# Kernel tuning notes

Hardware: AMD Instinct MI355X
Metric: run time of the kernel (lower is better)

The kernel has to match this reference:

```python
"""One inference step of a 4-layer adaLN-conditioned hybrid decoder trunk (Hymba-style parallel head groups).

Each layer has one mixer sub-layer. It applies an adaLN-modulated RMSNorm, then a single combined input projection whose columns are split among three parallel branches:
  A: short gated convolution, y = B * conv3(C * x) * silu(zA)
  B: gated DeltaNet (causal conv4 + SiLU on q/k/v, L2-normalised q/k, per-head decay, chunked delta rule, gated RMSNorm with silu(zB))
  C: dilated sliding-window attention with (window, dilation) head groups (128,1), (512,4), (2048,16) and partial rotary; the groups are combined by their softmax denominators, then multiplied by silu(zC)
The branch outputs are concatenated into a single output projection, followed by an adaLN-gated residual add. A final adaLN-modulated RMSNorm closes the trunk.

Inputs:
  x_prompt (BATCH, SEQ, D_MODEL), x_sample (DEC_BATCH, DEC_SEQ, D_MODEL)
  state_conv_a   (DEPTH, DEC_BATCH, A_CONV-1, A_WIDTH)        last conv-input rows (C*x) of branch A
  state_conv_b   (DEPTH, DEC_BATCH, B_CONV-1, B_QKV)          last pre-conv q/k/v rows of branch B
  state_gdn      (DEPTH, DEC_BATCH, B_HEADS, B_DK, B_DV)      DeltaNet matrix state
  cache_kv_w128  (DEPTH, DEC_BATCH, min(128, PAST_LEN), 2, C_HPG, HEAD_DIM)   rotated k / v rows of the last positions
  cache_kv_w512  (DEPTH, DEC_BATCH, min(512, PAST_LEN), 2, C_HPG, HEAD_DIM)
  cache_kv_w2048 (DEPTH, DEC_BATCH, min(2048, PAST_LEN), 2, C_HPG, HEAD_DIM)
  c_prompt (BATCH, D_MODEL), c_sample (DEC_BATCH, D_MODEL), then the weights.

Output tuple:
  y_prompt (BATCH, SEQ, D_MODEL), y_sample (DEC_BATCH, DEC_SEQ, D_MODEL),
  conv_a_prompt (DEPTH, BATCH, A_CONV-1, A_WIDTH), conv_a_sample (DEPTH, DEC_BATCH, A_CONV-1, A_WIDTH),
  conv_b_prompt (DEPTH, BATCH, B_CONV-1, B_QKV), conv_b_sample (DEPTH, DEC_BATCH, B_CONV-1, B_QKV),
  gdn_prompt (DEPTH, BATCH, B_HEADS, B_DK, B_DV), gdn_sample (DEPTH, DEC_BATCH, B_HEADS, B_DK, B_DV),
  kv128_prompt (DEPTH, BATCH, min(128, SEQ), 2, C_HPG, HEAD_DIM), kv128_sample (DEPTH, DEC_BATCH, DEC_SEQ, 2, C_HPG, HEAD_DIM),
  kv512_prompt (DEPTH, BATCH, min(512, SEQ), ...), kv512_sample (DEPTH, DEC_BATCH, DEC_SEQ, ...),
  kv2048_prompt (DEPTH, BATCH, min(2048, SEQ), ...), kv2048_sample (DEPTH, DEC_BATCH, DEC_SEQ, ...)
The *_sample kv entries are the new rows to append to the window buffers. The conv / gdn sample entries are the updated states.
"""
import math
import jax
import jax.numpy as jnp
from jax import lax

D_MODEL = 1024
BATCH = 8
SEQ = 2048
DEPTH = 4
DEC_BATCH = 128
DEC_SEQ = 4
PAST_LEN = 2048

HEAD_DIM = 64
A_GROUPS = 4
A_WIDTH = A_GROUPS * HEAD_DIM
A_CONV = 3
B_HEADS = 6
B_DK = HEAD_DIM
B_DV = HEAD_DIM
B_WIDTH = B_HEADS * B_DV
B_QKV = 2 * B_HEADS * B_DK + B_WIDTH
B_CONV = 4
GDN_CHUNK = 64
C_PAIRS = ((128, 1), (512, 4), (2048, 16))
C_HPG = 2
C_HEADS = len(C_PAIRS) * C_HPG
C_WIDTH = C_HEADS * HEAD_DIM
ATTN_BLOCK = 128
ROT_DIM = HEAD_DIM // 4
ROPE_THETA = 500000.0
MIX_WIDTH = A_WIDTH + B_WIDTH + C_WIDTH
EPS = 1e-6
NEG = -1e30
IN_SPLITS = (A_WIDTH, A_WIDTH, A_WIDTH, A_WIDTH,
             B_HEADS * B_DK, B_HEADS * B_DK, B_WIDTH, B_WIDTH, B_HEADS, B_HEADS,
             C_WIDTH, C_WIDTH, C_WIDTH, C_WIDTH)
IN_WIDTH = sum(IN_SPLITS)


def rmsnorm(x, w):
    xf = x.astype(jnp.float32)
    y = xf * lax.rsqrt(jnp.mean(xf * xf, axis=-1, keepdims=True) + EPS) * w.astype(jnp.float32)
    return y.astype(x.dtype)


def l2norm(x):
    return x * lax.rsqrt(jnp.sum(x * x, axis=-1, keepdims=True) + 1e-6)


def split_cols(u):
    out, start = [], 0
    for n in IN_SPLITS:
        out.append(u[..., start:start + n])
        start += n
    return out


def partial_rope(x, pos):
    half = ROT_DIM // 2
    inv_freq = ROPE_THETA ** (-jnp.arange(half, dtype=jnp.float32) * (2.0 / ROT_DIM))
    ang = pos.astype(jnp.float32)[:, None] * inv_freq[None, :]
    cos = jnp.cos(ang)[None, :, None, :]
    sin = jnp.sin(ang)[None, :, None, :]
    xf = x.astype(jnp.float32)
    x1, x2, rest = xf[..., :half], xf[..., half:ROT_DIM], xf[..., ROT_DIM:]
    return jnp.concatenate([x1 * cos - x2 * sin, x2 * cos + x1 * sin, rest], axis=-1).astype(x.dtype)


def causal_dwconv(x, buf, w):
    k_w = w.shape[0]
    t = x.shape[1]
    xp = jnp.concatenate([buf.astype(x.dtype), x], axis=1)
    y = xp[:, 0:t] * w[0]
    for j in range(1, k_w):
        y = y + xp[:, j:j + t] * w[j]
    return y, xp[:, -(k_w - 1):]


def gated_delta_rule(q, k, v, g, beta, s0):
    bsz, t, h, dk = k.shape
    dv = v.shape[-1]
    c = min(GDN_CHUNK, t)
    n = -(-t // c)
    pad = n * c - t

    def chunks(a):
        a = jnp.pad(a, [(0, 0), (0, pad)] + [(0, 0)] * (a.ndim - 2))
        a = a.reshape((bsz, n, c) + a.shape[2:])
        return jnp.moveaxis(a, 3, 1)

    qc, kc, vc, gc, bc = chunks(q), chunks(k), chunks(v), chunks(g), chunks(beta)
    gcum = jnp.cumsum(gc, axis=-1)
    tri = jnp.tril(jnp.ones((c, c), bool))
    strict = jnp.tril(jnp.ones((c, c), bool), -1)
    diff = gcum[..., :, None] - gcum[..., None, :]
    decay = jnp.where(tri, jnp.exp(jnp.where(tri, diff, 0.0)), 0.0)
    kb = kc * bc[..., None]
    lmat = jnp.where(strict, jnp.einsum('bhnid,bhnjd->bhnij', kb, kc) * decay, 0.0)
    eye = jnp.eye(c, dtype=jnp.float32)
    tinv = lax.linalg.triangular_solve(lmat + eye, jnp.broadcast_to(eye, lmat.shape),
                                       left_side=True, lower=True)
    u = tinv @ (vc * bc[..., None])
    w = tinv @ (kb * jnp.exp(gcum)[..., None])
    a_intra = jnp.einsum('bhnid,bhnjd->bhnij', qc, kc) * decay

    def step(s, xs):
        q_i, k_i, u_i, w_i, a_i, g_i = xs
        v_new = u_i - w_i @ s
        o = (q_i * jnp.exp(g_i)[..., None]) @ s + a_i @ v_new
        g_last = g_i[..., -1]
        s = s * jnp.exp(g_last)[..., None, None] + jnp.einsum(
            'bhcd,bhce->bhde', k_i * jnp.exp(g_last[..., None] - g_i)[..., None], v_new)
        return s, o

    xs = tuple(jnp.moveaxis(a, 2, 0) for a in (qc, kc, u, w, a_intra, gcum))
    s_fin, o = lax.scan(step, s0.astype(jnp.float32), xs)
    o = o.transpose(1, 0, 3, 2, 4).reshape(bsz, n * c, h, dv)[:, :t]
    return o, s_fin


def dilated_band_attention(q, k, v, dil, taps):
    bsz, t, h, d = q.shape
    ls = t // dil
    nb = -(-ls // ATTN_BLOCK)
    pad = nb * ATTN_BLOCK - ls

    def streams(a):
        a = a.reshape(bsz, ls, dil, h, d).transpose(0, 2, 1, 3, 4)
        a = jnp.pad(a, ((0, 0), (0, 0), (0, pad), (0, 0), (0, 0)))
        return a.reshape(bsz, dil, nb, ATTN_BLOCK, h, d).astype(jnp.float32)

    def with_prev(a):
        prev = jnp.pad(a[:, :, :-1], ((0, 0), (0, 0), (1, 0), (0, 0), (0, 0), (0, 0)))
        return jnp.concatenate([prev, a], axis=3)

    qs = streams(q)
    kk, vv = with_prev(streams(k)), with_prev(streams(v))
    s = jnp.einsum('brnqhd,brnkhd->brnqhk', qs, kk) * (HEAD_DIM ** -0.5)
    qi = jnp.arange(ATTN_BLOCK)[:, None]
    kj = jnp.arange(2 * ATTN_BLOCK)[None, :]
    dist = ATTN_BLOCK + qi - kj
    band = (dist >= 0) & (dist <= taps)
    blk = jnp.arange(nb)[:, None, None]
    valid = band[None] & ((blk > 0) | (kj >= ATTN_BLOCK)[None])
    s = jnp.where(valid[None, None, :, :, None, :], s, NEG)
    m = jnp.max(s, axis=-1, keepdims=True)
    p = jnp.exp(s - m)
    den = jnp.sum(p, axis=-1)
    o = jnp.einsum('brnqhk,brnkhd->brnqhd', p, vv) / den[..., None]
    lse = m[..., 0] + jnp.log(den)
    o = o.reshape(bsz, dil, nb * ATTN_BLOCK, h, d)[:, :, :ls].transpose(0, 2, 1, 3, 4).reshape(bsz, t, h, d)
    lse = lse.reshape(bsz, dil, nb * ATTN_BLOCK, h)[:, :, :ls].transpose(0, 2, 1, 3).reshape(bsz, t, h)
    return o, lse


def dilated_gather_attention(q, k, v, buf, dil, taps):
    bsz, td, h, d = q.shape
    lb = buf.shape[1]
    rel = jnp.arange(td)[:, None] - jnp.arange(taps + 1)[None, :] * dil
    in_new = rel >= 0
    idx_b = lb + rel
    valid = in_new | (idx_b >= 0)
    past = buf[:, jnp.clip(idx_b, 0, lb - 1)]
    ridx = jnp.clip(rel, 0, td - 1)
    sel = in_new[None, :, :, None, None]
    keys = jnp.where(sel, k[:, ridx], past[:, :, :, 0].astype(k.dtype)).astype(jnp.float32)
    vals = jnp.where(sel, v[:, ridx], past[:, :, :, 1].astype(v.dtype)).astype(jnp.float32)
    s = jnp.einsum('bqhd,bqkhd->bqhk', q.astype(jnp.float32), keys) * (HEAD_DIM ** -0.5)
    s = jnp.where(valid[None, :, None, :], s, NEG)
    m = jnp.max(s, axis=-1, keepdims=True)
    p = jnp.exp(s - m)
    den = jnp.sum(p, axis=-1)
    o = jnp.einsum('bqhk,bqkhd->bqhd', p, vals) / den[..., None]
    lse = m[..., 0] + jnp.log(den)
    return o, lse


def mixer_sublayer(hn, pos, buf_a, buf_b, s0, kv_bufs, w_in_l, w_out_l, conv_a_w_l, conv_b_w_l,
                   a_log_l, dt_bias_l, gdn_norm_w_l):
    bsz, t, _ = hn.shape
    u = hn @ w_in_l
    (a_x, a_cg, a_bg, a_z, b_q, b_k, b_v, b_z, b_a, b_b, c_q, c_k, c_v, c_z) = split_cols(u)

    a_conv, buf_a_new = causal_dwconv(a_cg * a_x, buf_a, conv_a_w_l)
    y_a = a_bg * a_conv * jax.nn.silu(a_z)

    qkv, buf_b_new = causal_dwconv(jnp.concatenate([b_q, b_k, b_v], axis=-1), buf_b, conv_b_w_l)
    qkv = jax.nn.silu(qkv).astype(jnp.float32)
    nqk = B_HEADS * B_DK
    gq = l2norm(qkv[..., :nqk].reshape(bsz, t, B_HEADS, B_DK)) * (B_DK ** -0.5)
    gk = l2norm(qkv[..., nqk:2 * nqk].reshape(bsz, t, B_HEADS, B_DK))
    gv = qkv[..., 2 * nqk:].reshape(bsz, t, B_HEADS, B_DV)
    g = -jnp.exp(a_log_l.astype(jnp.float32)) * jax.nn.softplus(
        b_a.astype(jnp.float32) + dt_bias_l.astype(jnp.float32))
    beta = jax.nn.sigmoid(b_b.astype(jnp.float32))
    o_b, s_new = gated_delta_rule(gq, gk, gv, g, beta, s0)
    y_b = rmsnorm(o_b, gdn_norm_w_l).reshape(bsz, t, B_WIDTH).astype(hn.dtype) * jax.nn.silu(b_z)

    cq = partial_rope(c_q.reshape(bsz, t, C_HEADS, HEAD_DIM), pos)
    ck = partial_rope(c_k.reshape(bsz, t, C_HEADS, HEAD_DIM), pos)
    cv = c_v.reshape(bsz, t, C_HEADS, HEAD_DIM)
    outs, lses, kv_new = [], [], []
    for gi, (win, dil) in enumerate(C_PAIRS):
        taps = win // dil
        qg = cq[:, :, gi * C_HPG:(gi + 1) * C_HPG]
        kg = ck[:, :, gi * C_HPG:(gi + 1) * C_HPG]
        vg = cv[:, :, gi * C_HPG:(gi + 1) * C_HPG]
        kv_rows = jnp.stack([kg, vg], axis=2)
        if kv_bufs is None:
            o, lse = dilated_band_attention(qg, kg, vg, dil, taps)
            kv_new.append(kv_rows[:, -min(win, t):])
        else:
            o, lse = dilated_gather_attention(qg, kg, vg, kv_bufs[gi], dil, taps)
            kv_new.append(kv_rows)
        outs.append(o)
        lses.append(lse)
    alpha = jax.nn.softmax(jnp.stack(lses, axis=2), axis=2)
    o_c = (jnp.stack(outs, axis=2) * alpha[..., None]).reshape(bsz, t, C_WIDTH).astype(hn.dtype)
    y_c = o_c * jax.nn.silu(c_z)

    mix = jnp.concatenate([y_a, y_b, y_c], axis=-1)
    return mix @ w_out_l, buf_a_new, buf_b_new, s_new, kv_new


def trunk(x, c, pos, conv_a_state, conv_b_state, gdn_state, kv_caches, w_in, w_out, w_ada, b_ada,
          norm_w, conv_a_w, conv_b_w, a_log, dt_bias, gdn_norm_w, final_norm_w, w_ada_final, b_ada_final):
    bsz = x.shape[0]
    new_a, new_b, new_g = [], [], []
    new_kv = [[] for _ in C_PAIRS]
    for l in range(DEPTH):
        if conv_a_state is None:
            buf_a = jnp.zeros((bsz, A_CONV - 1, A_WIDTH), x.dtype)
            buf_b = jnp.zeros((bsz, B_CONV - 1, B_QKV), x.dtype)
            s0 = jnp.zeros((bsz, B_HEADS, B_DK, B_DV), jnp.float32)
            kv_bufs = None
        else:
            buf_a = conv_a_state[l]
            buf_b = conv_b_state[l]
            s0 = gdn_state[l]
            kv_bufs = tuple(cc[l] for cc in kv_caches)
        shift, scale, gate = jnp.split(c @ w_ada[l] + b_ada[l], 3, axis=-1)
        hn = rmsnorm(x, norm_w[l]) * (1 + scale[:, None]) + shift[:, None]
        out, buf_a, buf_b, s_new, kv_rows = mixer_sublayer(
            hn, pos, buf_a, buf_b, s0, kv_bufs, w_in[l], w_out[l], conv_a_w[l], conv_b_w[l],
            a_log[l], dt_bias[l], gdn_norm_w[l])
        x = x + (1 + gate[:, None]) * out
        new_a.append(buf_a)
        new_b.append(buf_b)
        new_g.append(s_new)
        for gi in range(len(C_PAIRS)):
            new_kv[gi].append(kv_rows[gi])
    shift, scale = jnp.split(c @ w_ada_final + b_ada_final, 2, axis=-1)
    y = rmsnorm(x, final_norm_w) * (1 + scale[:, None]) + shift[:, None]
    return (y, jnp.stack(new_a), jnp.stack(new_b), jnp.stack(new_g),
            [jnp.stack(r) for r in new_kv])


def setup_inputs(seed: int = 0) -> dict:
    key = jax.random.key(seed)
    ks = jax.random.split(key, 24)
    f32 = jnp.float32

    def nrm(k, shape, s):
        return jax.random.normal(k, shape, f32) * s

    def kv(k, win):
        return nrm(k, (DEPTH, DEC_BATCH, min(win, PAST_LEN), 2, C_HPG, HEAD_DIM), 1.0)

    dt = jnp.exp(jax.random.uniform(ks[18], (DEPTH, B_HEADS), f32, math.log(1e-3), math.log(1e-1)))
    return {
        'x_prompt': nrm(ks[0], (BATCH, SEQ, D_MODEL), 1.0),
        'x_sample': nrm(ks[1], (DEC_BATCH, DEC_SEQ, D_MODEL), 1.0),
        'state_conv_a': nrm(ks[2], (DEPTH, DEC_BATCH, A_CONV - 1, A_WIDTH), 1.0),
        'state_conv_b': nrm(ks[3], (DEPTH, DEC_BATCH, B_CONV - 1, B_QKV), 1.0),
        'state_gdn': nrm(ks[4], (DEPTH, DEC_BATCH, B_HEADS, B_DK, B_DV), 0.1),
        'cache_kv_w128': kv(ks[5], C_PAIRS[0][0]),
        'cache_kv_w512': kv(ks[6], C_PAIRS[1][0]),
        'cache_kv_w2048': kv(ks[7], C_PAIRS[2][0]),
        'c_prompt': nrm(ks[8], (BATCH, D_MODEL), 1.0),
        'c_sample': nrm(ks[9], (DEC_BATCH, D_MODEL), 1.0),
        'w_in': nrm(ks[10], (DEPTH, D_MODEL, IN_WIDTH), D_MODEL ** -0.5),
        'w_out': nrm(ks[11], (DEPTH, MIX_WIDTH, D_MODEL), MIX_WIDTH ** -0.5),
        'w_ada': nrm(ks[12], (DEPTH, D_MODEL, 3 * D_MODEL), 0.1 * D_MODEL ** -0.5),
        'b_ada': nrm(ks[13], (DEPTH, 3 * D_MODEL), 0.01),
        'norm_w': 1.0 + nrm(ks[14], (DEPTH, D_MODEL), 0.02),
        'conv_a_w': nrm(ks[15], (DEPTH, A_CONV, A_WIDTH), A_CONV ** -0.5),
        'conv_b_w': nrm(ks[16], (DEPTH, B_CONV, B_QKV), B_CONV ** -0.5),
        'a_log': jnp.log(jax.random.uniform(ks[17], (DEPTH, B_HEADS), f32, 1.0, 16.0)),
        'dt_bias': dt + jnp.log(-jnp.expm1(-dt)),
        'gdn_norm_w': 1.0 + nrm(ks[19], (DEPTH, B_DV), 0.02),
        'final_norm_w': 1.0 + nrm(ks[20], (D_MODEL,), 0.02),
        'w_ada_final': nrm(ks[21], (D_MODEL, 2 * D_MODEL), 0.1 * D_MODEL ** -0.5),
        'b_ada_final': nrm(ks[22], (2 * D_MODEL,), 0.01),
    }


def reference(x_prompt, x_sample, state_conv_a, state_conv_b, state_gdn, cache_kv_w128, cache_kv_w512,
              cache_kv_w2048, c_prompt, c_sample, w_in, w_out, w_ada, b_ada, norm_w, conv_a_w, conv_b_w,
              a_log, dt_bias, gdn_norm_w, final_norm_w, w_ada_final, b_ada_final):
    pos_p = jnp.arange(x_prompt.shape[1])
    y_prompt, ca_p, cb_p, g_p, kv_p = trunk(
        x_prompt, c_prompt, pos_p, None, None, None, None, w_in, w_out, w_ada, b_ada, norm_w,
        conv_a_w, conv_b_w, a_log, dt_bias, gdn_norm_w, final_norm_w, w_ada_final, b_ada_final)
    pos_s = PAST_LEN + jnp.arange(x_sample.shape[1])
    y_sample, ca_s, cb_s, g_s, kv_s = trunk(
        x_sample, c_sample, pos_s, state_conv_a, state_conv_b, state_gdn,
        (cache_kv_w128, cache_kv_w512, cache_kv_w2048), w_in, w_out, w_ada, b_ada, norm_w,
        conv_a_w, conv_b_w, a_log, dt_bias, gdn_norm_w, final_norm_w, w_ada_final, b_ada_final)
    return (y_prompt, y_sample, ca_p, ca_s, cb_p, cb_s, g_p, g_s,
            kv_p[0], kv_s[0], kv_p[1], kv_s[1], kv_p[2], kv_s[2])
```

## Files before the change

kernel.hip:

```cpp
#include <hip/hip_runtime.h>
#include <cstdio>
#include <cstdint>
namespace pg8 {
#define PG8_LAS __attribute__((address_space(3)))
typedef unsigned short bf16_t;
typedef short bf16x8 __attribute__((ext_vector_type(8)));
typedef float f32x4 __attribute__((ext_vector_type(4)));
typedef unsigned u32x4 __attribute__((ext_vector_type(4)));
constexpr int BM = 256, BK = 64, HALF = 128, HTB = HALF * BK * 2  , STAGE_BYTES = 8 * HTB, NXCD = 8, WGM = 8;

__host__ __device__ __forceinline__ int lds_byte(int r, int c) { const int st = (r >> 4) * 2 + (c >> 5), rr = r & 15, cc = c & 31, ob = rr * 64 + cc * 2; return st * 1024 + (ob ^ (((ob >> 9) & 1) << 5)); }
__host__ __device__ __forceinline__ void stage_rc(int b, int& R, int& C) { const int st = b / 1024, sb = b % 1024, swz = sb ^ (((sb >> 9) & 1) << 5); R = (st >> 1) * 16 + swz / 64; C = (st & 1) * 32 + (swz % 64) / 2; }
__host__ __device__ __forceinline__ int perm32(int rho) { const int n = rho >> 4, i = rho & 15; return 8 * (i >> 2) + 4 * n + (i & 3); }

struct Unit { int pm, pn; };
struct Gemm { const bf16_t* A; const bf16_t* Bt; int M, N, K; };

struct StaticOrder {
    int nM, nN, nwg, G, c;
    __host__ __device__ void init(int M, int N, int G_, int c_) { nM = M / BM; nN = N / BM; nwg = nM * nN; G = G_; c = c_; }
    __host__ __device__ bool next(int i, Unit& u) const {
        const long L = (long)i * G + c; if (L >= nwg) return false;
        int wgid = (int)L; { const int q = nwg / NXCD, r = nwg % NXCD, xcd = wgid % NXCD, off = wgid / NXCD; wgid = (xcd < r ? xcd * (q + 1) : r * (q + 1) + (xcd - r) * q) + off; }
        const int nig = WGM * nN, gid = wgid / nig, fm = gid * WGM, gsz = (nM - fm) < WGM ? (nM - fm) : WGM;
        u.pm = fm + ((wgid % nig) % gsz); u.pn = (wgid % nig) / gsz; return true;
    }
    __device__ __forceinline__ void a_ready(const Unit&) const {}
    __device__ __forceinline__ void done(const Unit&) const {}
};

__device__ __forceinline__ unsigned cvt_pk_bf16(float lo, float hi) { unsigned r; asm volatile("v_cvt_pk_bf16_f32 %0, %1, %2" : "=v"(r) : "v"(lo), "v"(hi)); return r; }
template <class Epi, class Sched, bool ALIGN_EPI = false, bool SP2 = false>
__device__ __forceinline__ void gemm_phase(PG8_LAS unsigned char* lds, const Gemm g, const Sched& S, const Epi& E) {
    int tid_ = threadIdx.x; asm volatile("" : "+v"(tid_));
    const int tid = tid_, wid = __builtin_amdgcn_readfirstlane(tid >> 6), lane = tid & 63, wr = wid >> 2, wc = wid & 3, fr = lane & 15, fq = lane >> 4;
    const int K = g.K, nt = K / BK;
    unsigned voffA[2], voffB[2];
#pragma unroll
    for (int i = 0; i < 2; ++i) { int R, C; stage_rc(tid * 16 + i * 8192, R, C); const int Rb = Epi::PERM ? ((R & ~31) + perm32(R & 31)) : R;
        voffA[i] = (unsigned)(R * K + C) * 2u; voffB[i] = (unsigned)(Rb * K + C) * 2u; }
    const size_t kstep = (size_t)(BK * 2);
    const size_t hstep = (size_t)HALF * K * 2;
    const size_t tstep = 2 * hstep;
    const unsigned ldsw = (unsigned)wid * 1024u;
    const int aoff = lds_byte(wr * 64 + fr, fq * 8), boff = lds_byte(wc * 32 + fr, fq * 8);
#define PG8_SA(b, h) (((b) * 2 + (h)) * HTB)
#define PG8_SB(b, h) ((4 + (b) * 2 + (h)) * HTB)
#define PG8_STAGE(bufoff, gbase, voff) do { _Pragma("unroll") for (int _i = 0; _i < 2; ++_i) \
        __builtin_amdgcn_global_load_lds((const unsigned*)((const char*)(gbase) + (voff)[_i]), (PG8_LAS unsigned*)(lds + (bufoff) + ldsw + _i * 8192), 16, 0, 0); } while (0)
#define PG8_LDA(dst, b, h) do { _Pragma("unroll") for (int m = 0; m < 4; ++m) _Pragma("unroll") for (int k = 0; k < 2; ++k) dst[m][k] = *(const PG8_LAS bf16x8*)(lds + PG8_SA(b, h) + aoff + m * 2048 + k * 1024); } while (0)
#define PG8_LDB(dst, b, h) do { _Pragma("unroll") for (int n = 0; n < 2; ++n) _Pragma("unroll") for (int k = 0; k < 2; ++k) dst[n][k] = *(const PG8_LAS bf16x8*)(lds + PG8_SB(b, h) + boff + n * 2048 + k * 1024); } while (0)
#define PG8_MMA(ai, bj, At, Bt) do { __builtin_amdgcn_s_setprio(1); _Pragma("unroll") for (int m = 0; m < 4; ++m) _Pragma("unroll") for (int n = 0; n < 2; ++n) _Pragma("unroll") for (int k = 0; k < 2; ++k) \
        acc[ai][bj][m][n] = __builtin_amdgcn_mfma_f32_16x16x32_bf16(Bt[n][k], At[m][k], acc[ai][bj][m][n], 0, 0, 0); __builtin_amdgcn_s_setprio(0); } while (0)
#define PG8_WAIT_V(n) asm volatile("s_waitcnt vmcnt(" #n ")" ::: "memory")
#define PG8_WAIT_L(n) asm volatile("s_waitcnt lgkmcnt(" #n ")" ::: "memory")
#define PG8_BAR __builtin_amdgcn_s_barrier()
#define PG8_SCHED __builtin_amdgcn_sched_barrier(0)
    Unit cur, nxt; int ui = 0;
    if (!S.next(0, cur)) return;
    f32x4 acc[2][2][4][2];
#pragma unroll
    for (int a = 0; a < 2; ++a)
#pragma unroll
        for (int b = 0; b < 2; ++b)
#pragma unroll
            for (int m = 0; m < 4; ++m)
#pragma unroll
                for (int n = 0; n < 2; ++n) acc[a][b][m][n] = (f32x4){0.f, 0.f, 0.f, 0.f};
    bf16x8 At[4][2], B0[2][2], B1[2][2];
    const char* cA = (const char*)g.A + (size_t)cur.pm * tstep; const char* cB = (const char*)g.Bt + (size_t)cur.pn * tstep;
    S.a_ready(cur);
    if constexpr (SP2) {
        PG8_STAGE(PG8_SB(0, 0), cB, voffB); PG8_STAGE(PG8_SB(0, 1), cB + hstep, voffB); PG8_STAGE(PG8_SA(0, 0), cA, voffA); PG8_STAGE(PG8_SA(0, 1), cA + hstep, voffA);
        if (wr == 1) PG8_BAR;
        PG8_WAIT_V(2); PG8_BAR;
        PG8_STAGE(PG8_SB(1, 0), cB + kstep, voffB); PG8_STAGE(PG8_SA(1, 0), cA + kstep, voffA); PG8_STAGE(PG8_SB(1, 1), cB + hstep + kstep, voffB);
        PG8_WAIT_V(6); PG8_BAR;
    } else {
        PG8_STAGE(PG8_SB(0, 0), cB, voffB); PG8_STAGE(PG8_SA(0, 0), cA, voffA); PG8_STAGE(PG8_SB(0, 1), cB + hstep, voffB); PG8_STAGE(PG8_SA(0, 1), cA + hstep, voffA);
        if (wr == 1) PG8_BAR;
        PG8_WAIT_V(4); PG8_BAR;
        PG8_STAGE(PG8_SB(1, 0), cB + kstep, voffB); PG8_STAGE(PG8_SA(1, 0), cA + kstep, voffA); PG8_STAGE(PG8_SB(1, 1), cB + hstep + kstep, voffB);
        PG8_WAIT_V(6); PG8_BAR;
    }
    for (;;) {
        const bool has_next = S.next(ui + 1, nxt);
        const char* nA = has_next ? (const char*)g.A + (size_t)nxt.pm * tstep : cA; const char* nB = has_next ? (const char*)g.Bt + (size_t)nxt.pn * tstep : cB;
        for (int t = 0; t < nt; t += 2) {
            const bool last = (t == nt - 2);
            const char* a1 = cA + (size_t)(t + 1) * kstep;
            const char* a2 = last ? nA : cA + (size_t)(t + 2) * kstep; const char* b2 = last ? nB : cB + (size_t)(t + 2) * kstep;
            const char* a3 = a2 + kstep; const char* b3 = b2 + kstep;
            if (last && has_next) S.a_ready(nxt);
            if constexpr (SP2) {
            PG8_LDB(B0, 0, 0); PG8_LDB(B1, 0, 1); PG8_SCHED; PG8_LDA(At, 0, 0); PG8_STAGE(PG8_SA(1, 1), a1 + hstep, voffA);
            PG8_WAIT_V(8); PG8_WAIT_L(0); PG8_BAR; PG8_MMA(0, 0, At, B0); PG8_MMA(0, 1, At, B1); PG8_BAR; PG8_SCHED;
            PG8_LDA(At, 0, 1); PG8_STAGE(PG8_SB(0, 0), b2, voffB); PG8_STAGE(PG8_SB(0, 1), b2 + hstep, voffB); PG8_STAGE(PG8_SA(0, 0), a2, voffA);
            PG8_WAIT_V(8); PG8_WAIT_L(0); PG8_BAR; PG8_MMA(1, 0, At, B0); PG8_MMA(1, 1, At, B1); PG8_BAR; PG8_SCHED;
            PG8_LDB(B0, 1, 0); PG8_LDB(B1, 1, 1); PG8_SCHED; PG8_LDA(At, 1, 0); PG8_STAGE(PG8_SA(0, 1), a2 + hstep, voffA);
            PG8_WAIT_V(8); PG8_WAIT_L(0); PG8_BAR; PG8_MMA(0, 0, At, B0); PG8_MMA(0, 1, At, B1); PG8_BAR; PG8_SCHED;
            PG8_LDA(At, 1, 1); PG8_STAGE(PG8_SB(1, 0), b3, voffB); PG8_STAGE(PG8_SB(1, 1), b3 + hstep, voffB); PG8_STAGE(PG8_SA(1, 0), a3, voffA);
            PG8_WAIT_V(8); PG8_WAIT_L(0); PG8_BAR; PG8_MMA(1, 0, At, B0); PG8_MMA(1, 1, At, B1); PG8_BAR; PG8_SCHED;
            } else {
            PG8_LDB(B0, 0, 0); PG8_SCHED; PG8_LDA(At, 0, 0); PG8_STAGE(PG8_SA(1, 1), a1 + hstep, voffA);
            PG8_WAIT_L(8); PG8_BAR; PG8_WAIT_L(0); PG8_MMA(0, 0, At, B0); PG8_BAR; PG8_SCHED;
            PG8_LDB(B1, 0, 1); PG8_STAGE(PG8_SB(0, 0), b2, voffB);
            PG8_BAR; PG8_WAIT_L(0); PG8_MMA(0, 1, At, B1); PG8_BAR;
            PG8_LDA(At, 0, 1); PG8_STAGE(PG8_SA(0, 0), a2, voffA);
            PG8_BAR; PG8_WAIT_L(0); PG8_MMA(1, 0, At, B0); PG8_BAR; PG8_SCHED;
            PG8_STAGE(PG8_SB(0, 1), b2 + hstep, voffB);
            PG8_WAIT_V(6); PG8_BAR; PG8_MMA(1, 1, At, B1); PG8_BAR;
            PG8_LDB(B0, 1, 0); PG8_SCHED; PG8_LDA(At, 1, 0); PG8_STAGE(PG8_SA(0, 1), a2 + hstep, voffA);
            PG8_WAIT_L(8); PG8_BAR; PG8_WAIT_L(0); PG8_MMA(0, 0, At, B0); PG8_BAR; PG8_SCHED;
            PG8_LDB(B1, 1, 1); PG8_STAGE(PG8_SB(1, 0), b3, voffB);
            PG8_BAR; PG8_WAIT_L(0); PG8_MMA(0, 1, At, B1); PG8_BAR;
            PG8_LDA(At, 1, 1); PG8_STAGE(PG8_SA(1, 0), a3, voffA);
            PG8_BAR; PG8_WAIT_L(0); PG8_MMA(1, 0, At, B0); PG8_BAR; PG8_SCHED;
            PG8_STAGE(PG8_SB(1, 1), b3 + hstep, voffB);
            PG8_WAIT_V(6); PG8_BAR; PG8_MMA(1, 1, At, B1); PG8_BAR;
            }
        }
        if constexpr (ALIGN_EPI) { if (wr == 0) PG8_BAR; }
        if constexpr (!Epi::AFTER_DRAIN) { E(acc, cur, wr, wc, fr, fq); S.done(cur); }
        if (!has_next) break;
#pragma unroll
        for (int a = 0; a < 2; ++a)
#pragma unroll
            for (int b = 0; b < 2; ++b)
#pragma unroll
                for (int m = 0; m < 4; ++m)
#pragma unroll
                    for (int n = 0; n < 2; ++n) acc[a][b][m][n] = (f32x4){0.f, 0.f, 0.f, 0.f};
        cur = nxt; cA = nA; cB = nB; ++ui;
        if constexpr (ALIGN_EPI) { if (wr == 1) PG8_BAR; }
    }
    PG8_WAIT_V(0);
    if constexpr (!ALIGN_EPI) { if (wr == 0) PG8_BAR; }
    PG8_BAR;
    if constexpr (Epi::AFTER_DRAIN) { E.fused(acc, cur, wr, wc, fr, fq, lds, wid, lane); S.done(cur); }
#undef PG8_SA
#undef PG8_SB
#undef PG8_STAGE
#undef PG8_LDA
#undef PG8_LDB
#undef PG8_MMA
#undef PG8_WAIT_V
#undef PG8_WAIT_L
#undef PG8_BAR
#undef PG8_SCHED
}
}
namespace pg8 {
struct EpiU { static constexpr bool PERM = true, AFTER_DRAIN = false; bf16_t* O; int ldc;
    __device__ __forceinline__ void operator()(const f32x4 (&acc)[2][2][4][2], const Unit& u, int wr, int wc, int fr, int fq) const {
        const int row0 = u.pm * BM + wr * 64 + fr, col0 = u.pn * BM + wc * 32 + 8 * fq;
#pragma unroll
        for (int ai = 0; ai < 2; ++ai)
#pragma unroll
            for (int m = 0; m < 4; ++m) { bf16_t* rowp = O + (size_t)(row0 + ai * HALF + m * 16) * ldc + col0;
#pragma unroll
                for (int bj = 0; bj < 2; ++bj) { const f32x4 v0 = acc[ai][bj][m][0], v1 = acc[ai][bj][m][1];
                    u32x4 w; w.x = cvt_pk_bf16(v0[0], v0[1]); w.y = cvt_pk_bf16(v0[2], v0[3]); w.z = cvt_pk_bf16(v1[0], v1[1]); w.w = cvt_pk_bf16(v1[2], v1[3]);
                    *(u32x4*)(rowp + bj * HALF) = w; } }
    }
};
struct EpiMod { static constexpr bool PERM = false, AFTER_DRAIN = false; float* O; const float* b_ada; const float* b_fin;
    __device__ __forceinline__ void operator()(const f32x4 (&acc)[2][2][4][2], const Unit& u, int wr, int wc, int fr, int fq) const {
        const int colt = u.pn * BM; const float* bias = colt < 12288 ? b_ada + colt : b_fin + (colt - 12288);
        const int cl = wc * 32 + 4 * fq;
#pragma unroll
        for (int ai = 0; ai < 2; ++ai)
#pragma unroll
            for (int m = 0; m < 4; ++m) { const int row = ai * HALF + wr * 64 + m * 16 + fr;
                if (row < 136) {
#pragma unroll
                    for (int bj = 0; bj < 2; ++bj)
#pragma unroll
                        for (int n = 0; n < 2; ++n) { const int c = cl + bj * HALF + n * 16; const f32x4 bv = *(const f32x4*)(bias + c);
                            *(f32x4*)(O + (size_t)row * 14336 + colt + c) = acc[ai][bj][m][n] + bv; } } }
    }
};
struct EpiRes { static constexpr bool PERM = false, AFTER_DRAIN = false; const float* base_p; const float* base_s; float* X; const float* gate0;
    __device__ __forceinline__ void operator()(const f32x4 (&acc)[2][2][4][2], const Unit& u, int wr, int wc, int fr, int fq) const {
        const int cl = u.pn * BM + wc * 32 + 4 * fq;
#pragma unroll
        for (int ai = 0; ai < 2; ++ai)
#pragma unroll
            for (int m = 0; m < 4; ++m) { const int row = u.pm * BM + ai * HALF + wr * 64 + m * 16 + fr;
                const float* b = row < 16384 ? base_p + (size_t)row * 1024 : base_s + (size_t)(row - 16384) * 1024;
                const int brow = row < 16384 ? (row >> 11) : 8 + ((row - 16384) >> 2);
                const float* g = gate0 + (size_t)brow * 14336; float* o = X + (size_t)row * 1024;
#pragma unroll
                for (int bj = 0; bj < 2; ++bj)
#pragma unroll
                    for (int n = 0; n < 2; ++n) { const int c = cl + bj * HALF + n * 16; const f32x4 bv = *(const f32x4*)(b + c), gv = *(const f32x4*)(g + c);
                        *(f32x4*)(o + c) = bv + (gv + 1.0f) * acc[ai][bj][m][n]; } }
    }
};
}
using pg8::bf16_t; using pg8::bf16x8; using pg8::f32x4; using pg8::u32x4;
#ifdef HOST_EMU
#define DEVFN static inline
#define DEVMFN inline
#define LDSQ
#define GASQ
#else
#define DEVFN __device__ __forceinline__
#define DEVMFN __device__ __forceinline__
#define LDSQ __attribute__((address_space(3)))
#define GASQ __attribute__((address_space(1)))
#endif
typedef short s16x4 __attribute__((ext_vector_type(4)));
typedef float f32x2 __attribute__((ext_vector_type(2)));
typedef unsigned u32x2 __attribute__((ext_vector_type(2)));

constexpr int D_MODEL = 1024, SEQ = 2048, NBP = 8, NBS = 128, DSEQ = 4, DEPTH = 4;
constexpr int M_P = NBP * SEQ, M_S = NBS * DSEQ, M_T = M_P + M_S;
constexpr int IN_W = 4108, NU = 4096, NBROW = NBP + NBS;
constexpr int NMOD = 4 * 3072 + 2048;
constexpr int UC_AX = 0, UC_ACG = 256, UC_ABG = 512, UC_AZ = 768, UC_BQ = 1024, UC_BK = 1408, UC_BV = 1792, UC_BZ = 2176, UC_CQ = 2560, UC_CK = 2944, UC_CV = 3328, UC_CZ = 3712;
constexpr size_t MiB = 1u << 20;
constexpr size_t WS_CTL = 0, CTL_ZERO_BYTES = 1 * MiB;
constexpr size_t WS_WIN = 2 * MiB;
constexpr size_t WS_WOUT = 34 * MiB;
constexpr size_t WS_WADA = 42 * MiB;
constexpr size_t WS_WAB = 70 * MiB;
constexpr size_t WS_ROPE = 71 * MiB;
constexpr size_t WS_CB = 72 * MiB;
constexpr size_t WS_MOD = 73 * MiB;
constexpr size_t WS_AB = 82 * MiB;
constexpr size_t WS_LSE = 84 * MiB;
constexpr size_t WS_GSC = 86 * MiB;
constexpr size_t WS_X = 96 * MiB;
constexpr size_t WS_HN = 162 * MiB;
constexpr size_t WS_MIX = 196 * MiB;
constexpr size_t WS_OC = 230 * MiB;
constexpr size_t WS_U = 256 * MiB;
constexpr size_t WS_GDN = 400 * MiB;
constexpr size_t GDN_CHUNK_BYTES = 40960;
constexpr size_t WS_END = 480 * MiB;
constexpr size_t O_YP = 0, O_YS = 16777216, O_CAP = 17301504, O_CAS = 17317888, O_CBP = 17580032, O_CBS = 17690624, O_GP = 19460096, O_GS = 20246528,
                 O_K128P = 32829440, O_K128S = 33878016, O_K512P = 34402304, O_K512S = 38596608, O_K2048P = 39120896, O_K2048S = 55898112, O_END = 56422400;

DEVFN float bf_lo(unsigned u) { return __builtin_bit_cast(float, u << 16); }
DEVFN float bf_hi(unsigned u) { return __builtin_bit_cast(float, u & 0xffff0000u); }
DEVFN float bf2f(bf16_t h) { return __builtin_bit_cast(float, (unsigned)h << 16); }
DEVFN unsigned f2bf(float f) { unsigned u = __builtin_bit_cast(unsigned, f); return (u + 0x7fffu + ((u >> 16) & 1u)) >> 16; }
DEVFN unsigned pk2(float lo, float hi) { return f2bf(lo) | (f2bf(hi) << 16); }
DEVFN void unpack8(u32x4 v, float* f) { f[0] = bf_lo(v.x); f[1] = bf_hi(v.x); f[2] = bf_lo(v.y); f[3] = bf_hi(v.y); f[4] = bf_lo(v.z); f[5] = bf_hi(v.z); f[6] = bf_lo(v.w); f[7] = bf_hi(v.w); }
DEVFN u32x4 pack8(const float* f) { u32x4 v; v.x = pk2(f[0], f[1]); v.y = pk2(f[2], f[3]); v.z = pk2(f[4], f[5]); v.w = pk2(f[6], f[7]); return v; }
DEVFN float silu_f(float x) { return x / (1.f + expf(-x)); }
DEVFN float sigmoid_f(float x) { return 1.f / (1.f + expf(-x)); }
DEVFN float softplus_f(float x) { return x > 20.f ? x : log1pf(expf(x)); }

struct Args { const float* in[23]; float* out_; unsigned char* ws_; };
struct Ctx {
    int tid, lane, wave, cu, ncu;
    LDSQ unsigned char* lds;
    const Args* a;
};
#define x_prompt a->in[0]
#define x_sample a->in[1]
#define st_conv_a a->in[2]
#define st_conv_b a->in[3]
#define st_gdn a->in[4]
#define kv128 a->in[5]
#define kv512 a->in[6]
#define kv2048 a->in[7]
#define c_prompt a->in[8]
#define c_sample a->in[9]
#define w_in a->in[10]
#define w_out a->in[11]
#define w_ada a->in[12]
#define b_ada a->in[13]
#define norm_w a->in[14]
#define conv_a_w a->in[15]
#define conv_b_w a->in[16]
#define a_log a->in[17]
#define dt_bias a->in[18]
#define gdn_norm_w a->in[19]
#define final_norm_w a->in[20]
#define w_ada_final a->in[21]
#define b_ada_final a->in[22]
#define outp a->out_
#define wsp a->ws_
constexpr int LDS_QIDX = 131072 + 320 + 64;
constexpr int CW_QUEUE = 32768;
#define WSP(T, off) ((T*)(C.wsp + (off)))
#define LAS __attribute__((address_space(3)))
#define XB_TMO      128
#define XB_XCNT(j)  (256  + 64 * (j))
#define XB_XSUB(j)  (1280 + 64 * (j))
#define XB_XGEN(j)  (2304 + 64 * (j))
#define XB_TOP      3328
#define XB_TOPGEN   3392
#define XCD_BAR_WORDS 3456
#define XB_SPIN_CAP (1u << 18)

__device__ __forceinline__ unsigned xb_ld(unsigned* p)              { return __hip_atomic_load(p, __ATOMIC_RELAXED, __HIP_MEMORY_SCOPE_AGENT); }
__device__ __forceinline__ unsigned xb_add(unsigned* p, unsigned v) { return __hip_atomic_fetch_add(p, v, __ATOMIC_RELAXED, __HIP_MEMORY_SCOPE_AGENT); }
__device__ __forceinline__ unsigned xb_xcc_id() { return (unsigned)__builtin_amdgcn_s_getreg((3 << 11) | 20) & 0xFu; }
#define XB_SPIN(cond, bar) do { unsigned _sp = 0; while (cond) { __builtin_amdgcn_s_sleep(1); \
    if ((++_sp & 255u) == 0u) { if (xb_ld(&(bar)[XB_TMO])) break; if (_sp > XB_SPIN_CAP) { atomicAdd(&(bar)[XB_TMO], 1u); break; } } } } while (0)

struct XcdBarrier {
    unsigned* bar; unsigned x;
    volatile LAS unsigned* st;
};

__device__ __forceinline__ XcdBarrier xcd_barrier_post(unsigned* bar, volatile LAS unsigned* st) {
    XcdBarrier b; b.bar = bar; b.x = xb_xcc_id(); b.st = st;
    if (threadIdx.x == 0) (void)xb_add(&bar[XB_XCNT(b.x)], 1u);
    return b;
}
__device__ __forceinline__ void xcd_barrier_complete(unsigned* bar, unsigned x, unsigned& nloc, unsigned& nx) {
    const unsigned G = gridDim.x * gridDim.y * gridDim.z;
    unsigned sum, cnt, mine, sp = 0u;
    for (;;) {
        sum = 0u; cnt = 0u; mine = 0u;
#pragma unroll
        for (unsigned j = 0; j < 16; ++j) { const unsigned c = xb_ld(&bar[XB_XCNT(j)]); sum += c; cnt += (c > 0u) ? 1u : 0u; mine = (j == x) ? c : mine; }
        if (sum == G) break;
        __builtin_amdgcn_s_sleep(1);
        if ((++sp & 255u) == 0u) { if (xb_ld(&bar[XB_TMO])) break; if (sp > XB_SPIN_CAP) { atomicAdd(&bar[XB_TMO], 1u); break; } }
    }
    nloc = mine > 0u ? mine : 1u; nx = cnt > 0u ? cnt : 1u;
}

__device__ __forceinline__ void xcd_barrier(const XcdBarrier& b) {
    asm volatile("s_waitcnt vmcnt(0)" ::: "memory");
    __syncthreads();
    if (threadIdx.x == 0) {
        unsigned* bar = b.bar;
        __builtin_amdgcn_s_waitcnt(0);
        unsigned nloc = b.st[0], nx = b.st[1];
        if (nloc == 0u) { xcd_barrier_complete(bar, b.x, nloc, nx); b.st[0] = nloc; b.st[1] = nx; }
        const unsigned old = xb_add(&bar[XB_XSUB(b.x)], 1u);
        const unsigned gen = old / nloc;
        if (old + 1u == (gen + 1u) * nloc) {
            __builtin_amdgcn_fence(__ATOMIC_RELEASE, "agent");
            asm volatile("s_waitcnt vmcnt(0)" ::: "memory");
            const unsigned og = xb_add(&bar[XB_TOP], 1u);
            const unsigned tg = og / nx;
            if (og + 1u == (tg + 1u) * nx) xb_add(&bar[XB_TOPGEN], 1u);
            else XB_SPIN(xb_ld(&bar[XB_TOPGEN]) == tg, bar);
            __builtin_amdgcn_fence(__ATOMIC_ACQUIRE, "agent");
            xb_add(&bar[XB_XGEN(b.x)], 1u);
            asm volatile("s_waitcnt vmcnt(0)" ::: "memory");
        } else {
            XB_SPIN(xb_ld(&bar[XB_XGEN(b.x)]) == gen, bar);
            __builtin_amdgcn_fence(__ATOMIC_ACQUIRE, "agent");
            asm volatile("s_waitcnt vmcnt(0)" ::: "memory");
        }
    }
    __syncthreads();
}
#define SYNC() __syncthreads()
#define WAVE_LDS_FENCE() do { asm volatile("s_waitcnt lgkmcnt(0)" ::: "memory"); } while (0)
#define COMPILER_MEM_FENCE() asm volatile("" ::: "memory")
#define FAST_SIN(x) __sinf(x)
#define FAST_COS(x) __cosf(x)
DEVFN f32x4 mfma16(bf16x8 a, bf16x8 b, f32x4 c) { return __builtin_amdgcn_mfma_f32_16x16x32_bf16(a, b, c, 0, 0, 0); }
DEVFN float shfl_xor_f(float v, int m) { return __shfl_xor(v, m); }
DEVFN float shfl_f(float v, int src) { return __shfl(v, src); }
DEVFN float shfl_up_f(float v, int d) { return __shfl_up(v, d); }
DEVFN Ctx relaunder(const Ctx& C0) {
    Ctx C = C0; int tid = C0.tid; asm volatile("" : "+v"(tid)); C.tid = tid; C.lane = tid & 63; C.wave = __builtin_amdgcn_readfirstlane(tid >> 6); return C;
}
DEVFN float FMA_OP(float a, float b, float c) { float r; asm("v_fma_f32 %0, %1, %2, %3" : "=v"(r) : "v"(a), "v"(b), "v"(c)); return r; }
#define QUEUE_PULL(p) __hip_atomic_fetch_add((p), 1u, __ATOMIC_RELAXED, __HIP_MEMORY_SCOPE_AGENT)
DEVFN float wave_sum(float v) {
#pragma unroll
    for (int o = 1; o < 64; o <<= 1) v += shfl_xor_f(v, o);
    return v;
}
DEVFN void p0_transpose_item(const float* W, int N, int nsrc0, bf16_t* WT, int ndst0, int k0, LDSQ float* scr, int lane) {
#pragma unroll 8
    for (int i = 0; i < 32; ++i) { const int kk = 2 * i + (lane >> 5); scr[kk * 33 + (lane & 31)] = W[(size_t)(k0 + kk) * N + nsrc0 + (lane & 31)]; }
    WAVE_LDS_FENCE();
    const int c = lane & 7;
#pragma unroll
    for (int j = 0; j < 4; ++j) { const int n = (lane >> 3) + 8 * j; const LDSQ float* s = scr + (8 * c) * 33 + n;
        u32x4 o; o.x = pk2(s[0 * 33], s[1 * 33]); o.y = pk2(s[2 * 33], s[3 * 33]); o.z = pk2(s[4 * 33], s[5 * 33]); o.w = pk2(s[6 * 33], s[7 * 33]);
        *(u32x4*)(WT + (size_t)(ndst0 + n) * 1024 + k0 + 8 * c) = o; }
    WAVE_LDS_FENCE();
}
DEVFN void phase_p0a(const Ctx& C) {
    LDSQ float* scr = (LDSQ float*)(C.lds + C.wave * 16384);
    const int gw = C.cu * 8 + C.wave, NGW = C.ncu * 8;
    bf16_t* WIN = WSP(bf16_t, WS_WIN); bf16_t* WOUT = WSP(bf16_t, WS_WOUT); bf16_t* WADA = WSP(bf16_t, WS_WADA);
    constexpr int I_IN = 4 * 16 * 128, I_OUT = 4 * 16 * 32, I_ADA = 4 * 16 * 96, I_FIN = 16 * 64;
    for (int it = gw; it < I_IN + I_OUT + I_ADA + I_FIN; it += NGW) {
        int r = it;
        if (r < I_IN) { const int l = r / 2048, rr = r % 2048, kb = rr / 128, nb = rr % 128, nd = 32 * nb, ns = nd < 2560 ? nd : nd + 12;
            p0_transpose_item(C.w_in + (size_t)l * 1024 * IN_W, IN_W, ns, WIN + (size_t)l * 4096 * 1024, nd, 64 * kb, scr, C.lane); continue; }
        r -= I_IN;
        if (r < I_OUT) { const int l = r / 512, rr = r % 512, kb = rr / 32, nb = rr % 32;
            p0_transpose_item(C.w_out + (size_t)l * 1024 * 1024, 1024, 32 * nb, WOUT + (size_t)l * 1024 * 1024, 32 * nb, 64 * kb, scr, C.lane); continue; }
        r -= I_OUT;
        if (r < I_ADA) { const int l = r / 1536, rr = r % 1536, kb = rr / 96, nb = rr % 96;
            p0_transpose_item(C.w_ada + (size_t)l * 1024 * 3072, 3072, 32 * nb, WADA + (size_t)l * 3072 * 1024, 32 * nb, 64 * kb, scr, C.lane); continue; }
        r -= I_ADA;
        { const int kb = r / 64, nb = r % 64;
            p0_transpose_item(C.w_ada_final, 2048, 32 * nb, WADA + (size_t)12288 * 1024, 32 * nb, 64 * kb, scr, C.lane); }
    }
    const int gt = C.cu * 512 + C.tid, NGT = C.ncu * 512;
    float* WAB = WSP(float, WS_WAB);
    for (int i = gt; i < 4 * 12 * 1024; i += NGT) { const int l = i / 12288, j = (i / 1024) % 12, k = i % 1024; WAB[i] = C.w_in[((size_t)l * 1024 + k) * IN_W + 2560 + j]; }
    unsigned* CB = WSP(unsigned, WS_CB);
    for (int i = gt; i < 256 * 512; i += NGT) { const int row = i / 512, c = 2 * (i % 512); float a = 0.f, b = 0.f;
        if (row < NBP) { a = C.c_prompt[row * 1024 + c]; b = C.c_prompt[row * 1024 + c + 1]; }
        else if (row < NBROW) { a = C.c_sample[(row - NBP) * 1024 + c]; b = C.c_sample[(row - NBP) * 1024 + c + 1]; }
        CB[i] = pk2(a, b); }
    float* ROPE = WSP(float, WS_ROPE);
    for (int i = gt; i < 2052 * 8; i += NGT) { const int pos = i >> 3, j = i & 7;
        const float invf[8] = {1.0f, 0.1939227432012558f, 0.03760603070259094f, 0.007292664609849453f, 0.0014142135623842478f, 0.00027424818836152554f, 5.3182957344688475e-05f, 1.0313385246263351e-05f};
        float fr = 1.0f;
#pragma unroll
        for (int q = 0; q < 8; ++q) fr = (j == q) ? invf[q] : fr;
        const float ang = (float)pos * fr;
        const double a = (double)ang, tw = 6.283185307179586476925;
        const double kq = __builtin_floor(a / tw + 0.5); const float red = (float)(a - kq * tw);
        ROPE[pos * 16 + j] = FAST_COS(red); ROPE[pos * 16 + 8 + j] = FAST_SIN(red); }
}
DEVFN int brow_of(int m) { return m < M_P ? (m >> 11) : NBP + ((m - M_P) >> 2); }
DEVFN const float* xrow_l0(const Ctx& C, int m) { return m < M_P ? C.x_prompt + (size_t)m * 1024 : C.x_sample + (size_t)(m - M_P) * 1024; }
DEVFN void phase_norm(const Ctx& C, int l) {
    const int gw = C.cu * 8 + C.wave, NGW = C.ncu * 8;
    const float* X = WSP(float, WS_X); bf16_t* HN = WSP(bf16_t, WS_HN); float* AB = WSP(float, WS_AB);
    const float* MOD = WSP(float, WS_MOD); const float* WAB = WSP(float, WS_WAB) + l * 12 * 1024;
    const f32x4* nw = (const f32x4*)(C.norm_w + l * 1024) + C.lane;
    for (int m = gw; m < M_T; m += NGW) {
        const f32x4* xr = (const f32x4*)(l == 0 ? xrow_l0(C, m) : X + (size_t)m * 1024) + C.lane;
        const float* mod = MOD + (size_t)brow_of(m) * NMOD + l * 3072;
        f32x4 v[4]; float s = 0.f;
#pragma unroll
        for (int j = 0; j < 4; ++j) { v[j] = xr[64 * j]; s += (v[j].x * v[j].x + v[j].y * v[j].y) + (v[j].z * v[j].z + v[j].w * v[j].w); }
        const float rstd = 1.f / sqrtf(wave_sum(s) * (1.f / 1024.f) + 1e-6f);
#pragma unroll
        for (int j = 0; j < 4; ++j) { const f32x4 w = nw[64 * j], sh = ((const f32x4*)mod)[64 * j + C.lane], sc = ((const f32x4*)(mod + 1024))[64 * j + C.lane];
            v[j] = v[j] * rstd * w * (sc + 1.0f) + sh; }
        u32x2* o8 = (u32x2*)(HN + (size_t)m * 1024) + C.lane;
#pragma unroll
        for (int j = 0; j < 4; ++j) { u32x2 o; o.x = pk2(v[j].x, v[j].y); o.y = pk2(v[j].z, v[j].w); o8[64 * j] = o; }
        float myab = 0.f;
#pragma unroll
        for (int q = 0; q < 12; ++q) { float d = 0.f;
#pragma unroll
            for (int j = 0; j < 4; ++j) { const f32x4 w = ((const f32x4*)(WAB + q * 1024))[64 * j + C.lane]; d += (v[j].x * w.x + v[j].y * w.y) + (v[j].z * w.z + v[j].w * w.w); }
            d = wave_sum(d); myab = (C.lane == q) ? d : myab; }
        if (C.lane < 12) AB[(size_t)m * 16 + C.lane] = myab;
    }
}
DEVFN void phase_final(const Ctx& C) {
    const int gw = C.cu * 8 + C.wave, NGW = C.ncu * 8;
    const float* X = WSP(float, WS_X); const float* MOD = WSP(float, WS_MOD);
    const f32x4* nw = (const f32x4*)C.final_norm_w + C.lane;
    for (int m = gw; m < M_T; m += NGW) {
        const f32x4* xr = (const f32x4*)(X + (size_t)m * 1024) + C.lane;
        const float* mod = MOD + (size_t)brow_of(m) * NMOD + 12288;
        f32x4 v[4]; float s = 0.f;
#pragma unroll
        for (int j = 0; j < 4; ++j) { v[j] = xr[64 * j]; s += (v[j].x * v[j].x + v[j].y * v[j].y) + (v[j].z * v[j].z + v[j].w * v[j].w); }
        const float rstd = 1.f / sqrtf(wave_sum(s) * (1.f / 1024.f) + 1e-6f);
        f32x4* o = (f32x4*)(C.outp + (m < M_P ? O_YP + (size_t)m * 1024 : O_YS + (size_t)(m - M_P) * 1024)) + C.lane;
#pragma unroll
        for (int j = 0; j < 4; ++j) { const f32x4 w = nw[64 * j], sh = ((const f32x4*)mod)[64 * j + C.lane], sc = ((const f32x4*)(mod + 1024))[64 * j + C.lane];
            o[64 * j] = v[j] * rstd * w * (sc + 1.0f) + sh; }
    }
}
DEVFN bf16x8 lds_frag(const LDSQ bf16_t* base, int ld, int row, int col) { return *(const LDSQ bf16x8*)(base + row * ld + col); }
DEVFN bf16x8 glb_frag(const bf16_t* base, int ld, int row, int col) { return *(const bf16x8*)(base + (size_t)row * ld + col); }
DEVFN bf16x8 zero_frag() { bf16x8 z = {0, 0, 0, 0, 0, 0, 0, 0}; return z; }
DEVFN u32x2 pack4(f32x4 v) { u32x2 o; o.x = pk2(v.x, v.y); o.y = pk2(v.z, v.w); return o; }
constexpr int LDP = 72;
constexpr float NEG_BIG = -1e30f;
DEVFN int inv_perm(int c) { return (c & 32) | (((c >> 2) & 3) << 3) | (((c >> 4) & 1) << 2) | (c & 3); }
DEVFN bf16x8 acc_pair_frag(f32x4 lo, f32x4 hi) { const u32x4 u = {pk2(lo.x, lo.y), pk2(lo.z, lo.w), pk2(hi.x, hi.y), pk2(hi.z, hi.w)}; return __builtin_bit_cast(bf16x8, u); }

DEVFN void conv_a_item(const Ctx& C, int l, int item) {
    const bf16_t* U = WSP(bf16_t, WS_U); bf16_t* MIX = WSP(bf16_t, WS_MIX);
    const int rl = C.tid >> 5, ch = (C.tid & 31) * 8;
    float w[3][8];
#pragma unroll
    for (int j = 0; j < 3; ++j)
#pragma unroll
        for (int e = 0; e < 8; ++e) w[j][e] = C.conv_a_w[(l * 3 + j) * 256 + ch + e];
    for (int pass = 0; pass < 4; ++pass) {
        const int m = item * 64 + pass * 16 + rl;
        const bool smp = m >= M_P; const int b = smp ? (m - M_P) >> 2 : m >> 11, t = smp ? (m - M_P) & 3 : m & 2047;
        float P[3][8];
#pragma unroll
        for (int j = 0; j < 3; ++j) { const int tt = t - 2 + j;
            if (tt >= 0) { const size_t r = (size_t)(m - 2 + j) * NU; float a[8], c[8];
                unpack8(*(const u32x4*)(U + r + UC_AX + ch), a); unpack8(*(const u32x4*)(U + r + UC_ACG + ch), c);
#pragma unroll
                for (int e = 0; e < 8; ++e) P[j][e] = a[e] * c[e]; }
            else if (smp) { const float* s = C.st_conv_a + ((size_t)(l * NBS + b) * 2 + (tt + 2)) * 256 + ch;
#pragma unroll
                for (int e = 0; e < 8; ++e) P[j][e] = s[e]; }
            else {
#pragma unroll
                for (int e = 0; e < 8; ++e) P[j][e] = 0.f; } }
        float bg[8], z[8], y[8];
        unpack8(*(const u32x4*)(U + (size_t)m * NU + UC_ABG + ch), bg); unpack8(*(const u32x4*)(U + (size_t)m * NU + UC_AZ + ch), z);
#pragma unroll
        for (int e = 0; e < 8; ++e) y[e] = bg[e] * (w[0][e] * P[0][e] + w[1][e] * P[1][e] + w[2][e] * P[2][e]) * silu_f(z[e]);
        *(u32x4*)(MIX + (size_t)m * 1024 + ch) = pack8(y);
        const int last = smp ? 4 : 2048;
        if (t >= last - 2) { float* o = C.outp + (smp ? O_CAS + ((size_t)(l * NBS + b) * 2 + (t - 2)) * 256 : O_CAP + ((size_t)(l * NBP + b) * 2 + (t - 2046)) * 256) + ch;
#pragma unroll
            for (int e = 0; e < 8; ++e) o[e] = P[2][e]; }
    }
}

constexpr int GP_KN = 0, GP_QN = 9216, GP_VBT = 18432, GP_KBGT = 27648, GP_KDT = 36864, GP_LB = 46080, GP_TR = 55296, GP_TT = 64512, GP_AM = 73728, GP_WM = 82944,
              GP_LF = 92160  , GP_PT = 109568  , GP_QT = 112128  , GP_G = 114688  ;
DEVFN void gdn_prep_item(const Ctx& C, int l, int item) {
    const int b = item / 192, h = (item / 32) % 6, n = item % 32;
    const int lane = C.lane, quad = lane >> 4, l15 = lane & 15, wave = C.wave;
    const bf16_t* U = WSP(bf16_t, WS_U); const float* AB = WSP(float, WS_AB);
    unsigned char* cbase = C.wsp + WS_GDN + (size_t)item * GDN_CHUNK_BYTES;
    bf16_t* gWm = (bf16_t*)cbase; bf16_t* gQG = (bf16_t*)(cbase + 8192); bf16_t* gAm = (bf16_t*)(cbase + 16384); bf16_t* gKDt = (bf16_t*)(cbase + 24576); bf16_t* gUt = (bf16_t*)(cbase + 32768);
    LDSQ bf16_t* Kn = (LDSQ bf16_t*)(C.lds + GP_KN); LDSQ bf16_t* Qn = (LDSQ bf16_t*)(C.lds + GP_QN); LDSQ bf16_t* VbT = (LDSQ bf16_t*)(C.lds + GP_VBT);
    LDSQ bf16_t* KbgT = (LDSQ bf16_t*)(C.lds + GP_KBGT); LDSQ bf16_t* KDt = (LDSQ bf16_t*)(C.lds + GP_KDT); LDSQ bf16_t* Lb = (LDSQ bf16_t*)(C.lds + GP_LB);
    LDSQ bf16_t* Tr = (LDSQ bf16_t*)(C.lds + GP_TR); LDSQ bf16_t* Tt = (LDSQ bf16_t*)(C.lds + GP_TT); LDSQ bf16_t* Am = (LDSQ bf16_t*)(C.lds + GP_AM); LDSQ bf16_t* Wm = (LDSQ bf16_t*)(C.lds + GP_WM);
    LDSQ float* Lf = (LDSQ float*)(C.lds + GP_LF); LDSQ bf16_t* PT = (LDSQ bf16_t*)(C.lds + GP_PT); LDSQ bf16_t* QT = (LDSQ bf16_t*)(C.lds + GP_QT);
    LDSQ float* gl = (LDSQ float*)(C.lds + GP_G); LDSQ float* gcl = gl + 64; LDSQ float* betal = gl + 128;
    const int i = C.tid >> 3, cg = C.tid & 7, t = 64 * n + i;
    const size_t row = (size_t)b * 2048 + t;
    float q[8], k[8], v[8], xq[8], xk[8], xv[8];
#pragma unroll
    for (int e = 0; e < 8; ++e) { q[e] = 0.f; k[e] = 0.f; v[e] = 0.f; xq[e] = 0.f; xk[e] = 0.f; xv[e] = 0.f; }
    const int cq = h * 64 + 8 * cg;
#pragma unroll
    for (int j = 0; j < 4; ++j) { const int tt = t - 3 + j;
        if (tt >= 0) { const bf16_t* ur = U + (row - 3 + j) * NU + cq;
            unpack8(*(const u32x4*)(ur + UC_BQ), xq); unpack8(*(const u32x4*)(ur + UC_BK), xk); unpack8(*(const u32x4*)(ur + UC_BV), xv);
            const float* wr_ = C.conv_b_w + (size_t)(l * 4 + j) * 1152 + cq;
#pragma unroll
            for (int e = 0; e < 8; ++e) { q[e] += xq[e] * wr_[e]; k[e] += xk[e] * wr_[384 + e]; v[e] += xv[e] * wr_[768 + e]; } } }
    if (n == 31 && i >= 61) { float* o = C.outp + O_CBP + ((size_t)(l * NBP + b) * 3 + (i - 61)) * 1152 + cq;
#pragma unroll
        for (int e = 0; e < 8; ++e) { o[e] = xq[e]; o[384 + e] = xk[e]; o[768 + e] = xv[e]; } }
    float sq = 0.f, sk = 0.f;
#pragma unroll
    for (int e = 0; e < 8; ++e) { q[e] = silu_f(q[e]); k[e] = silu_f(k[e]); v[e] = silu_f(v[e]); sq += q[e] * q[e]; sk += k[e] * k[e]; }
    sq += shfl_xor_f(sq, 1); sq += shfl_xor_f(sq, 2); sq += shfl_xor_f(sq, 4);
    sk += shfl_xor_f(sk, 1); sk += shfl_xor_f(sk, 2); sk += shfl_xor_f(sk, 4);
    const float rq = 0.125f / sqrtf(sq + 1e-6f), rk = 1.0f / sqrtf(sk + 1e-6f);
#pragma unroll
    for (int e = 0; e < 8; ++e) { q[e] *= rq; k[e] *= rk; }
    if (cg == 0) { const float ga = AB[row * 16 + h], gb = AB[row * 16 + 6 + h];
        gl[i] = -expf(C.a_log[l * 6 + h]) * softplus_f(ga + C.dt_bias[l * 6 + h]); betal[i] = sigmoid_f(gb); }
    for (int e = C.tid; e < 2 * 64 * LDP / 2; e += 512) ((LDSQ unsigned*)Tr)[e] = 0u;
    SYNC();
    if (wave == 0) { float x = gl[lane];
#pragma unroll
        for (int d = 1; d < 64; d <<= 1) { const float y = shfl_up_f(x, d); if (lane >= d) x += y; }
        gcl[lane] = x; }
    SYNC();
    const float gci = gcl[i], glast = gcl[63], bi = betal[i];
    const float egc = expf(gci), ekd = expf(glast - gci);
    {
        float tq[8];
#pragma unroll
        for (int e = 0; e < 8; ++e) tq[e] = q[e] * egc;
        { const int c0 = 32 * (cg >> 2) + 16 * (cg & 1) + 4 * ((cg >> 1) & 1);
            *(u32x2*)(gQG + i * 64 + c0) = (u32x2){pk2(tq[0], tq[1]), pk2(tq[2], tq[3])}; *(u32x2*)(gQG + i * 64 + c0 + 8) = (u32x2){pk2(tq[4], tq[5]), pk2(tq[6], tq[7])}; }
        *(LDSQ u32x4*)(Kn + i * LDP + 8 * cg) = pack8(k); *(LDSQ u32x4*)(Qn + i * LDP + 8 * cg) = pack8(q);
#pragma unroll
        for (int e = 0; e < 8; ++e) { const int d = 8 * cg + e;
            VbT[d * LDP + i] = (bf16_t)f2bf(v[e] * bi); KbgT[d * LDP + i] = (bf16_t)f2bf(k[e] * bi * egc); KDt[d * LDP + inv_perm(i)] = (bf16_t)f2bf(k[e] * ekd); }
    }
    SYNC();
#pragma unroll 1
    for (int jj = 0; jj < 4; ++jj) { const int job = wave * 4 + jj, type = job >> 4, it = (job & 15) >> 2, jt = job & 3;
        if (it < jt) { if (type == 1) {
#pragma unroll
                for (int r = 0; r < 4; ++r) Am[(16 * it + 4 * quad + r) * LDP + inv_perm(16 * jt + l15)] = 0; }
            continue; }
        f32x4 acc = {0.f, 0.f, 0.f, 0.f};
#pragma unroll
        for (int s = 0; s < 2; ++s) { const bf16x8 a = lds_frag(type ? Qn : Kn, LDP, 16 * it + l15, 32 * s + 8 * quad), bb = lds_frag(Kn, LDP, 16 * jt + l15, 32 * s + 8 * quad);
            acc = mfma16(a, bb, acc); }
        const int jc = 16 * jt + l15; const float gj = gcl[jc];
#pragma unroll
        for (int r = 0; r < 4; ++r) { const int ir = 16 * it + 4 * quad + r; const float gi = gcl[ir];
            if (type == 0) { const float val = (ir > jc) ? betal[ir] * acc[r] * expf(gi - gj) : 0.f; Lf[ir * 68 + jc] = val; Lb[ir * LDP + jc] = (bf16_t)f2bf(val); }
            else { const float val = (ir >= jc) ? acc[r] * expf(gi - gj) : 0.f; Am[ir * LDP + inv_perm(jc)] = (bf16_t)f2bf(val); } }
    }
    SYNC();
    if (wave == 0) { const int blk = quad, c = l15; float x[16];
#pragma unroll
        for (int ii = 0; ii < 16; ++ii) { float s = (ii == c) ? 1.f : 0.f;
#pragma unroll
            for (int jx = 0; jx < ii; ++jx) s -= Lf[(16 * blk + ii) * 68 + 16 * blk + jx] * x[jx];
            x[ii] = s; }
#pragma unroll
        for (int ii = 0; ii < 16; ++ii) Tr[(16 * blk + ii) * LDP + 16 * blk + c] = (bf16_t)f2bf(x[ii]);
        *(LDSQ u32x4*)(Tt + (16 * blk + c) * LDP + 16 * blk) = pack8(x); *(LDSQ u32x4*)(Tt + (16 * blk + c) * LDP + 16 * blk + 8) = pack8(x + 8); }
    SYNC();
    if (wave < 2) { const int rb = 2 * wave + 1, cb = 2 * wave; LDSQ bf16_t* pt = PT + wave * 16 * 40;
        bf16x8 a = quad < 2 ? lds_frag(Lb, LDP, 16 * rb + l15, 16 * cb + 8 * quad) : zero_frag();
        bf16x8 bb = quad < 2 ? lds_frag(Tt, LDP, 16 * cb + l15, 16 * cb + 8 * quad) : zero_frag();
        f32x4 z = {0.f, 0.f, 0.f, 0.f}; f32x4 p = mfma16(a, bb, z);
        *(LDSQ u32x2*)(pt + l15 * 40 + 4 * quad) = pack4(p);
        WAVE_LDS_FENCE();
        a = quad < 2 ? lds_frag(Tr, LDP, 16 * rb + l15, 16 * rb + 8 * quad) : zero_frag();
        bb = quad < 2 ? lds_frag(pt, 40, l15, 8 * quad) : zero_frag();
        f32x4 r4 = mfma16(a, bb, z); r4 = -r4;
#pragma unroll
        for (int r = 0; r < 4; ++r) Tr[(16 * rb + 4 * quad + r) * LDP + 16 * cb + l15] = (bf16_t)f2bf(r4[r]);
        *(LDSQ u32x2*)(Tt + (16 * cb + l15) * LDP + 16 * rb + 4 * quad) = pack4(r4); }
    SYNC();
    if (wave < 4) { const int it2 = wave >> 1, jt2 = wave & 1;
        const bf16x8 a = lds_frag(Lb, LDP, 32 + 16 * it2 + l15, 8 * quad), bb = lds_frag(Tt, LDP, 16 * jt2 + l15, 8 * quad);
        f32x4 z = {0.f, 0.f, 0.f, 0.f}; const f32x4 p = mfma16(a, bb, z);
        *(LDSQ u32x2*)(QT + (16 * jt2 + l15) * 40 + 16 * it2 + 4 * quad) = pack4(p); }
    SYNC();
    if (wave < 4) { const int it2 = wave >> 1, jt2 = wave & 1;
        const bf16x8 a = lds_frag(Tr, LDP, 32 + 16 * it2 + l15, 32 + 8 * quad), bb = lds_frag(QT, 40, 16 * jt2 + l15, 8 * quad);
        f32x4 z = {0.f, 0.f, 0.f, 0.f}; f32x4 r4 = mfma16(a, bb, z); r4 = -r4;
#pragma unroll
        for (int r = 0; r < 4; ++r) Tr[(32 + 16 * it2 + 4 * quad + r) * LDP + 16 * jt2 + l15] = (bf16_t)f2bf(r4[r]);
        *(LDSQ u32x2*)(Tt + (16 * jt2 + l15) * LDP + 32 + 16 * it2 + 4 * quad) = pack4(r4); }
    SYNC();
#pragma unroll 1
    for (int jj = 0; jj < 4; ++jj) { const int job = wave * 4 + jj, type = job >> 4, it = (job & 15) >> 2, nt = job & 3;
        f32x4 acc = {0.f, 0.f, 0.f, 0.f};
#pragma unroll
        for (int s = 0; s < 2; ++s) { const bf16x8 a = lds_frag(Tr, LDP, 16 * it + l15, 32 * s + 8 * quad), bb = lds_frag(type ? KbgT : VbT, LDP, 16 * nt + l15, 32 * s + 8 * quad);
            acc = mfma16(a, bb, acc); }
        if (type == 0) *(u32x2*)(gUt + (16 * nt + l15) * 64 + 16 * it + 4 * quad) = pack4(acc);
        else {
#pragma unroll
            for (int r = 0; r < 4; ++r) Wm[(16 * it + 4 * quad + r) * LDP + inv_perm(16 * nt + l15)] = (bf16_t)f2bf(acc[r]); } }
    SYNC();
    { const int r = C.tid >> 3, c8 = (C.tid & 7) * 8;
        *(u32x4*)(gWm + r * 64 + c8) = *(const LDSQ u32x4*)(Wm + r * LDP + c8);
        *(u32x4*)(gAm + r * 64 + c8) = *(const LDSQ u32x4*)(Am + r * LDP + c8);
        *(u32x4*)(gKDt + r * 64 + c8) = *(const LDSQ u32x4*)(KDt + r * LDP + c8);
        if (C.tid == 0) WSP(float, WS_GSC)[item] = expf(glast); }
    SYNC();
}

constexpr int SB_A = 0, SB_ABUF = 46080  , SB_O = 92160  , SB_OBUF = 17408, SB_DEC = 126976  ;
DEVFN void scan_ld(u32x4 (&r)[10], const unsigned char* cbase, int lt) {
#pragma unroll
    for (int k = 0; k < 10; ++k) r[k] = *(const u32x4*)(cbase + (size_t)(lt + 256 * k) * 16);
}
DEVFN void scan_st(const u32x4 (&r)[10], LDSQ unsigned char* abuf, int lt) {
#pragma unroll
    for (int k = 0; k < 10; ++k) { const int p = lt + 256 * k, mat = p >> 9, row = (p & 511) >> 3, c8 = p & 7; *(LDSQ u32x4*)(abuf + mat * 9216 + row * 144 + c8 * 16) = r[k]; }
}
DEVFN void scan_zld(u32x4 (&z)[2], const bf16_t* U, int b, int h, int n, int lw, int lane) {
    const size_t m = (size_t)b * 2048 + 64 * n + 16 * lw + (lane >> 2); const bf16_t* zp = U + m * NU + UC_BZ + h * 64 + 16 * (lane & 3);
    z[0] = *(const u32x4*)zp; z[1] = *(const u32x4*)(zp + 8);
}
DEVFN void scan_epi(const Ctx& C, const u32x4 (&z)[2], const LDSQ float* obuf, const float (&nw)[16], int b, int h, int n, int lw, int lane) {
    const int row = 16 * lw + (lane >> 2), c0 = 16 * (lane & 3); float o[16], zf[16]; float ss = 0.f;
#pragma unroll
    for (int q = 0; q < 4; ++q) { const f32x4 v = *(const LDSQ f32x4*)(obuf + row * 68 + c0 + 4 * q); o[4 * q] = v.x; o[4 * q + 1] = v.y; o[4 * q + 2] = v.z; o[4 * q + 3] = v.w; ss += (v.x * v.x + v.y * v.y) + (v.z * v.z + v.w * v.w); }
    ss += shfl_xor_f(ss, 1); ss += shfl_xor_f(ss, 2);
    const float rstd = 1.0f / sqrtf(ss * (1.f / 64.f) + 1e-6f);
    unpack8(z[0], zf); unpack8(z[1], zf + 8);
#pragma unroll
    for (int e = 0; e < 16; ++e) o[e] = o[e] * rstd * nw[e] * silu_f(zf[e]);
    bf16_t* mp = WSP(bf16_t, WS_MIX) + ((size_t)b * 2048 + 64 * n + row) * 1024 + 256 + h * 64 + c0;
    *(u32x4*)mp = pack8(o); *(u32x4*)(mp + 8) = pack8(o + 8);
}
DEVFN void scan_compute(LDSQ unsigned char* abuf, LDSQ float* obuf, f32x4 (&S)[4], float dec, int w, int quad, int l15) {
    const LDSQ bf16_t* Wm = (const LDSQ bf16_t*)abuf; const LDSQ bf16_t* QG = Wm + 4608; const LDSQ bf16_t* Am = Wm + 2 * 4608; const LDSQ bf16_t* KD = Wm + 3 * 4608; const LDSQ bf16_t* Ut = Wm + 4 * 4608;
    const bf16x8 bS0 = acc_pair_frag(S[0], S[1]), bS1 = acc_pair_frag(S[2], S[3]);
    f32x4 vn[4];
#pragma unroll
    for (int it = 0; it < 4; ++it) { f32x4 acc = {0.f, 0.f, 0.f, 0.f};
        acc = mfma16(lds_frag(Wm, LDP, 16 * it + l15, 8 * quad), bS0, acc); acc = mfma16(lds_frag(Wm, LDP, 16 * it + l15, 32 + 8 * quad), bS1, acc);
        const u32x2 u2 = *(const LDSQ u32x2*)(Ut + (16 * w + l15) * LDP + 16 * it + 4 * quad);
        vn[it] = (f32x4){bf_lo(u2.x), bf_hi(u2.x), bf_lo(u2.y), bf_hi(u2.y)} - acc; }
    const bf16x8 bV0 = acc_pair_frag(vn[0], vn[1]), bV1 = acc_pair_frag(vn[2], vn[3]);
#pragma unroll
    for (int kt = 0; kt < 4; ++kt) { f32x4 acc = S[kt] * dec;
        acc = mfma16(lds_frag(KD, LDP, 16 * kt + l15, 8 * quad), bV0, acc); acc = mfma16(lds_frag(KD, LDP, 16 * kt + l15, 32 + 8 * quad), bV1, acc);
        S[kt] = acc; }
#pragma unroll
    for (int it = 0; it < 4; ++it) { f32x4 acc = {0.f, 0.f, 0.f, 0.f};
        acc = mfma16(lds_frag(QG, LDP, 16 * it + l15, 8 * quad), bS0, acc); acc = mfma16(lds_frag(QG, LDP, 16 * it + l15, 32 + 8 * quad), bS1, acc);
        acc = mfma16(lds_frag(Am, LDP, 16 * it + l15, 8 * quad), bV0, acc); acc = mfma16(lds_frag(Am, LDP, 16 * it + l15, 32 + 8 * quad), bV1, acc);
#pragma unroll
        for (int r = 0; r < 4; ++r) obuf[(16 * it + 4 * quad + r) * 68 + 16 * w + l15] = acc[r]; }
}
DEVFN void gdn_scan_unit(const Ctx& C, int l, int unit) {
    const int b = unit / 6, h = unit % 6;
    const int lane = C.lane, quad = lane >> 4, l15 = lane & 15, w = C.wave;
    const bf16_t* U = WSP(bf16_t, WS_U);
    const unsigned char* g0 = C.wsp + WS_GDN + (size_t)unit * 32 * GDN_CHUNK_BYTES;
    LDSQ unsigned char* A0 = C.lds + SB_A; LDSQ float* O0 = (LDSQ float*)(C.lds + SB_O); LDSQ float* decl = (LDSQ float*)(C.lds + SB_DEC);
    const bool comp = w < 4; const int lw = w & 3, lt = C.tid & 255;
    f32x4 S[4];
#pragma unroll
    for (int kt = 0; kt < 4; ++kt) S[kt] = (f32x4){0.f, 0.f, 0.f, 0.f};
    u32x4 ra[10], ze[2], zo[2]; float nw[16];
    if (!comp) {
#pragma unroll
        for (int e = 0; e < 16; ++e) nw[e] = C.gdn_norm_w[l * 64 + 16 * (lane & 3) + e];
        if (lt < 32) decl[lt] = WSP(float, WS_GSC)[unit * 32 + lt];
        scan_ld(ra, g0, lt); scan_st(ra, A0, lt); scan_ld(ra, g0 + GDN_CHUNK_BYTES, lt);
    }
    SYNC();
#pragma unroll 1
    for (int n = 0; n < 32; n += 2) {
        if (comp) scan_compute(A0, O0, S, decl[n], w, quad, l15);
        else { scan_st(ra, A0 + SB_ABUF, lt);
            if (n + 2 < 32) scan_ld(ra, g0 + (size_t)(n + 2) * GDN_CHUNK_BYTES, lt);
            scan_zld(ze, U, b, h, n, lw, lane);
            if (n > 0) scan_epi(C, zo, O0 + SB_OBUF / 4, nw, b, h, n - 1, lw, lane); }
        SYNC();
        if (comp) scan_compute(A0 + SB_ABUF, O0 + SB_OBUF / 4, S, decl[n + 1], w, quad, l15);
        else { if (n + 2 < 32) scan_st(ra, A0, lt);
            if (n + 3 < 32) scan_ld(ra, g0 + (size_t)(n + 3) * GDN_CHUNK_BYTES, lt);
            scan_zld(zo, U, b, h, n + 1, lw, lane);
            scan_epi(C, ze, O0, nw, b, h, n, lw, lane); }
        SYNC();
    }
    if (!comp) scan_epi(C, zo, O0 + SB_OBUF / 4, nw, b, h, 31, lw, lane);
    else { float* og = C.outp + O_GP + ((size_t)(l * NBP + b) * 6 + h) * 4096;
#pragma unroll
        for (int kt = 0; kt < 4; ++kt)
#pragma unroll
            for (int r = 0; r < 4; ++r) og[(16 * kt + 4 * quad + r) * 64 + 16 * w + l15] = S[kt][r]; }
    SYNC();
}

DEVFN void gdn_sample_item(const Ctx& C, int l, int witem, LDSQ float* kq) {
    const int b = witem / 6, h = witem % 6, d = C.lane, m0 = M_P + 4 * b;
    const bf16_t* U = WSP(bf16_t, WS_U); bf16_t* MIX = WSP(bf16_t, WS_MIX); const float* AB = WSP(float, WS_AB);
    float qv[4], kv[4], vv[4];
    {
        float xp[3][7];
#pragma unroll
        for (int c = 0; c < 3; ++c) { const int ch = c * 384 + h * 64 + d;
#pragma unroll
            for (int j = 0; j < 3; ++j) xp[c][j] = C.st_conv_b[((size_t)(l * NBS + b) * 3 + j) * 1152 + ch];
#pragma unroll
            for (int i = 0; i < 4; ++i) xp[c][3 + i] = bf2f(U[(size_t)(m0 + i) * NU + (c == 0 ? UC_BQ : c == 1 ? UC_BK : UC_BV) + h * 64 + d]);
#pragma unroll
            for (int j = 0; j < 3; ++j) C.outp[O_CBS + ((size_t)(l * NBS + b) * 3 + j) * 1152 + ch] = xp[c][4 + j];
            float wt[4];
#pragma unroll
            for (int j = 0; j < 4; ++j) wt[j] = C.conv_b_w[(size_t)(l * 4 + j) * 1152 + ch];
#pragma unroll
            for (int i = 0; i < 4; ++i) { const float y = silu_f(wt[0] * xp[c][i] + wt[1] * xp[c][i + 1] + wt[2] * xp[c][i + 2] + wt[3] * xp[c][i + 3]);
                if (c == 0) qv[i] = y; else if (c == 1) kv[i] = y; else vv[i] = y; } }
    }
#pragma unroll
    for (int i = 0; i < 4; ++i) { const float sq = wave_sum(qv[i] * qv[i]), sk = wave_sum(kv[i] * kv[i]); qv[i] *= 0.125f / sqrtf(sq + 1e-6f); kv[i] *= 1.0f / sqrtf(sk + 1e-6f); }
    float S[64];
    const float* s0 = C.st_gdn + ((size_t)(l * NBS + b) * 6 + h) * 4096 + d;
#pragma unroll
    for (int dk = 0; dk < 64; ++dk) S[dk] = s0[dk * 64];
    const float alog = -expf(C.a_log[l * 6 + h]), dtb = C.dt_bias[l * 6 + h], nw = C.gdn_norm_w[l * 64 + d];
#pragma unroll 1
    for (int i = 0; i < 4; ++i) {
        const float g = alog * softplus_f(AB[(size_t)(m0 + i) * 16 + h] + dtb), beta = sigmoid_f(AB[(size_t)(m0 + i) * 16 + 6 + h]);
        const float eg = expf(g);
        float qi = qv[0], ki = kv[0], vi = vv[0];
#pragma unroll
        for (int j = 1; j < 4; ++j) { qi = (i == j) ? qv[j] : qi; ki = (i == j) ? kv[j] : ki; vi = (i == j) ? vv[j] : vi; }
        WAVE_LDS_FENCE();
        kq[d] = ki; kq[64 + d] = qi;
        WAVE_LDS_FENCE();
        float ks0 = 0.f, ks1 = 0.f, ks2 = 0.f, ks3 = 0.f;
#pragma unroll
        for (int d0 = 0; d0 < 64; d0 += 4) { const f32x4 ka = *(const LDSQ f32x4*)(kq + d0);
            ks0 = FMA_OP(ka.x, S[d0], ks0); ks1 = FMA_OP(ka.y, S[d0 + 1], ks1); ks2 = FMA_OP(ka.z, S[d0 + 2], ks2); ks3 = FMA_OP(ka.w, S[d0 + 3], ks3); }
        const float vn = beta * (vi - eg * ((ks0 + ks1) + (ks2 + ks3)));
        float o0 = 0.f, o1 = 0.f, o2 = 0.f, o3 = 0.f;
#pragma unroll
        for (int d0 = 0; d0 < 64; d0 += 4) { const f32x4 ka = *(const LDSQ f32x4*)(kq + d0), qa = *(const LDSQ f32x4*)(kq + 64 + d0);
            S[d0] = FMA_OP(eg, S[d0], ka.x * vn); S[d0 + 1] = FMA_OP(eg, S[d0 + 1], ka.y * vn); S[d0 + 2] = FMA_OP(eg, S[d0 + 2], ka.z * vn); S[d0 + 3] = FMA_OP(eg, S[d0 + 3], ka.w * vn);
            o0 = FMA_OP(qa.x, S[d0], o0); o1 = FMA_OP(qa.y, S[d0 + 1], o1); o2 = FMA_OP(qa.z, S[d0 + 2], o2); o3 = FMA_OP(qa.w, S[d0 + 3], o3); }
        const float o = (o0 + o1) + (o2 + o3);
        const float ssq = wave_sum(o * o); const float rstd = 1.0f / sqrtf(ssq * (1.f / 64.f) + 1e-6f);
        const float z = bf2f(U[(size_t)(m0 + i) * NU + UC_BZ + h * 64 + d]);
        MIX[(size_t)(m0 + i) * 1024 + 256 + h * 64 + d] = (bf16_t)f2bf(o * rstd * nw * silu_f(z));
    }
    float* so = C.outp + O_GS + ((size_t)(l * NBS + b) * 6 + h) * 4096 + d;
#pragma unroll
    for (int dk = 0; dk < 64; ++dk) so[dk * 64] = S[dk];
}

constexpr int AT_K = 0  , AT_Q = 36864  , AT_VT = 55296  , VTP = 296;
DEVFN void rope8(float* x1, float* x2, const float* cs) {
#pragma unroll
    for (int e = 0; e < 8; ++e) { const float a = x1[e], bq = x2[e]; x1[e] = a * cs[e] - bq * cs[8 + e]; x2[e] = bq * cs[e] + a * cs[8 + e]; }
}
DEVFN void attn_prompt_unit(const Ctx& C, int l, int unit) {
    const int g = unit >> 8, uu = unit & 255, b = uu >> 5, h2 = (uu >> 4) & 1, rest = uu & 15;
    const int dil = g == 0 ? 1 : g == 1 ? 4 : 16, nb = g == 0 ? 16 : g == 1 ? 4 : 1, win = g == 0 ? 128 : g == 1 ? 512 : 2048;
    const int r = rest / nb, n = rest % nb, hh = 2 * g + h2;
    const int lane = C.lane, quad = lane >> 4, l15 = lane & 15, w = C.wave;
    const bf16_t* U = WSP(bf16_t, WS_U); const float* ROPE = WSP(float, WS_ROPE); bf16_t* OC = WSP(bf16_t, WS_OC); float* LSE = WSP(float, WS_LSE);
    LDSQ bf16_t* Kl = (LDSQ bf16_t*)(C.lds + AT_K); LDSQ bf16_t* Ql = (LDSQ bf16_t*)(C.lds + AT_Q); LDSQ bf16_t* VT = (LDSQ bf16_t*)(C.lds + AT_VT);
    float* kvout = C.outp + (g == 0 ? O_K128P : g == 1 ? O_K512P : O_K2048P) + (size_t)(l * NBP + b) * win * 256;
    for (int p = 0; p < 4; ++p) { const int idx = C.tid + 512 * p, kk = idx >> 3, c = idx & 7;
        const int mpos = 128 * (n - 1) + kk; const bool ok = mpos >= 0; const int t = mpos * dil + r;
        const bf16_t* ur = U + ((size_t)b * 2048 + (ok ? t : 0)) * NU + hh * 64;
        float v8[8];
        if (ok) unpack8(*(const u32x4*)(ur + UC_CV + 8 * c), v8); else {
#pragma unroll
            for (int e = 0; e < 8; ++e) v8[e] = 0.f; }
#pragma unroll
        for (int e = 0; e < 8; ++e) VT[(8 * c + e) * VTP + kk] = (bf16_t)f2bf(v8[e]);
        const bool wout = (n == nb - 1) && kk >= 128; float* orow = kvout + (size_t)(t - (2048 - win)) * 256 + h2 * 64;
        if (wout) {
#pragma unroll
            for (int e = 0; e < 8; ++e) orow[128 + 8 * c + e] = v8[e]; }
        if (c == 0) { float x1[8], x2[8];
            if (ok) { unpack8(*(const u32x4*)(ur + UC_CK), x1); unpack8(*(const u32x4*)(ur + UC_CK + 8), x2); float cs[16];
#pragma unroll
                for (int e = 0; e < 16; ++e) cs[e] = ROPE[t * 16 + e];
                rope8(x1, x2, cs); }
            else {
#pragma unroll
                for (int e = 0; e < 8; ++e) { x1[e] = 0.f; x2[e] = 0.f; } }
            *(LDSQ u32x4*)(Kl + kk * LDP) = pack8(x1); *(LDSQ u32x4*)(Kl + kk * LDP + 8) = pack8(x2);
            if (wout) {
#pragma unroll
                for (int e = 0; e < 8; ++e) { orow[e] = x1[e]; orow[8 + e] = x2[e]; } } }
        else if (c >= 2) { u32x4 kx = {0u, 0u, 0u, 0u}; if (ok) kx = *(const u32x4*)(ur + UC_CK + 8 * c);
            *(LDSQ u32x4*)(Kl + kk * LDP + 8 * c) = kx;
            if (wout) { float k8[8]; unpack8(kx, k8);
#pragma unroll
                for (int e = 0; e < 8; ++e) orow[8 * c + e] = k8[e]; } }
    }
    for (int p = 0; p < 2; ++p) { const int idx = C.tid + 512 * p, qq = idx >> 3, c = idx & 7;
        const int t = (128 * n + qq) * dil + r; const bf16_t* ur = U + ((size_t)b * 2048 + t) * NU + UC_CQ + hh * 64;
        if (c == 0) { float x1[8], x2[8], cs[16]; unpack8(*(const u32x4*)(ur), x1); unpack8(*(const u32x4*)(ur + 8), x2);
#pragma unroll
            for (int e = 0; e < 16; ++e) cs[e] = ROPE[t * 16 + e];
            rope8(x1, x2, cs);
            *(LDSQ u32x4*)(Ql + qq * LDP) = pack8(x1); *(LDSQ u32x4*)(Ql + qq * LDP + 8) = pack8(x2); }
        else if (c >= 2) *(LDSQ u32x4*)(Ql + qq * LDP + 8 * c) = *(const u32x4*)(ur + 8 * c); }
    for (int e = C.tid; e < 64 * 40; e += 512) VT[(e / 40) * VTP + 256 + (e % 40)] = 0;
    SYNC();
    const int q0 = 16 * w, qi = q0 + l15;
    f32x4 st[9]; float mx = NEG_BIG;
#pragma unroll
    for (int kt = 0; kt < 9; ++kt) { f32x4 acc = {0.f, 0.f, 0.f, 0.f};
#pragma unroll
        for (int s = 0; s < 2; ++s) acc = mfma16(lds_frag(Kl, LDP, 16 * (w + kt) + l15, 32 * s + 8 * quad), lds_frag(Ql, LDP, qi, 32 * s + 8 * quad), acc);
#pragma unroll
        for (int rr = 0; rr < 4; ++rr) { const int kj = 16 * (w + kt) + 4 * quad + rr, dist = 128 + qi - kj; const bool valid = dist >= 0 && dist <= 128 && (n > 0 || kj >= 128);
            acc[rr] = valid ? acc[rr] * 0.125f : NEG_BIG; mx = fmaxf(mx, acc[rr]); }
        st[kt] = acc; }
    mx = fmaxf(mx, shfl_xor_f(mx, 16)); mx = fmaxf(mx, shfl_xor_f(mx, 32));
    float den = 0.f;
#pragma unroll
    for (int kt = 0; kt < 9; ++kt)
#pragma unroll
        for (int rr = 0; rr < 4; ++rr) { const float p = st[kt][rr] > -1e29f ? expf(st[kt][rr] - mx) : 0.f; st[kt][rr] = p; den += p; }
    den += shfl_xor_f(den, 16); den += shfl_xor_f(den, 32);
    const float inv = 1.0f / den;
    const int tq = (128 * n + qi) * dil + r; const size_t mrow = (size_t)b * 2048 + tq;
#pragma unroll
    for (int dt = 0; dt < 4; ++dt) { f32x4 acc = {0.f, 0.f, 0.f, 0.f};
#pragma unroll
        for (int pr = 0; pr < 5; ++pr) { const int ta = 2 * pr, tb = 2 * pr + 1;
            const u32x2 plo = pack4(st[ta]); u32x2 phi = {0u, 0u}; if (tb < 9) phi = pack4(st[tb < 9 ? tb : 8]);
            const u32x4 bu = {plo.x, plo.y, phi.x, phi.y};
            const LDSQ bf16_t* vr = VT + (16 * dt + l15) * VTP + 4 * quad;
            const u32x2 alo = *(const LDSQ u32x2*)(vr + 16 * (w + ta)), ahi = *(const LDSQ u32x2*)(vr + 16 * (w + tb));
            const u32x4 au = {alo.x, alo.y, ahi.x, ahi.y};
            acc = mfma16(__builtin_bit_cast(bf16x8, au), __builtin_bit_cast(bf16x8, bu), acc); }
        *(u32x2*)(OC + mrow * 384 + hh * 64 + 16 * dt + 4 * quad) = pack4(acc * inv); }
    if (quad == 0) LSE[mrow * 8 + hh] = mx + logf(den);
    SYNC();
}

constexpr int AS_NEW = 0  , AS_Q = 12288  , AS_CMB = 18432  , AS_O = 55296  , AS_L = 61440  ;
DEVFN void attn_sample_b(const Ctx& C, int l, int b) {
    const bf16_t* U = WSP(bf16_t, WS_U); const float* ROPE = WSP(float, WS_ROPE); bf16_t* MIX = WSP(bf16_t, WS_MIX);
    LDSQ float* NEW = (LDSQ float*)(C.lds + AS_NEW); LDSQ float* Qs = (LDSQ float*)(C.lds + AS_Q); LDSQ float* CMB = (LDSQ float*)(C.lds + AS_CMB);
    LDSQ float* OS = (LDSQ float*)(C.lds + AS_O); LDSQ float* LS = (LDSQ float*)(C.lds + AS_L);
    const int lane = C.lane, w = C.wave;
#pragma unroll 1
    for (int g = 0; g < 3; ++g) {
        const int i2 = C.tid >> 7, e0 = (C.tid & 127) * 2; const size_t m = M_P + 4 * b + i2; const int pos = 2048 + i2;
        float* orow = C.outp + (g == 0 ? O_K128S : g == 1 ? O_K512S : O_K2048S) + ((size_t)(l * NBS + b) * 4 + i2) * 256;
#pragma unroll
        for (int k2 = 0; k2 < 2; ++k2) { const int e = e0 + k2, kvs = e >> 7, h2 = (e >> 6) & 1, d = e & 63; const int hh = 2 * g + h2;
            const bf16_t* ur = U + m * NU + (kvs ? UC_CV : UC_CK) + hh * 64; float val = bf2f(ur[d]);
            if (!kvs && d < 16) { const int f = d & 7; const float cs = ROPE[pos * 16 + f], sn = ROPE[pos * 16 + 8 + f];
                val = d < 8 ? val * cs - bf2f(ur[d + 8]) * sn : val * cs + bf2f(ur[d - 8]) * sn; }
            NEW[(g * 4 + i2) * 256 + e] = val; orow[e] = val; }
        const int h2 = (C.tid >> 6) & 1, d = C.tid & 63, hh = 2 * g + h2; const bf16_t* ur = U + m * NU + UC_CQ + hh * 64; float val = bf2f(ur[d]);
        if (d < 16) { const int f = d & 7; const float cs = ROPE[pos * 16 + f], sn = ROPE[pos * 16 + 8 + f];
            val = d < 8 ? val * cs - bf2f(ur[d + 8]) * sn : val * cs + bf2f(ur[d - 8]) * sn; }
        Qs[(g * 4 + i2) * 128 + h2 * 64 + d] = val * 0.125f;
    }
    SYNC();
    const int i = w & 3, half = w >> 2;
#pragma unroll 1
    for (int g = 0; g < 3; ++g) {
        const int dil = g == 0 ? 1 : g == 1 ? 4 : 16, lb = g == 0 ? 128 : g == 1 ? 512 : 2048;
        const float* cache = (g == 0 ? C.kv128 : g == 1 ? C.kv512 : C.kv2048) + (size_t)(l * NBS + b) * lb * 256;
        const f32x4 q4 = *(const LDSQ f32x4*)(Qs + (g * 4 + i) * 128 + (lane & 31) * 4);
        float mrun = NEG_BIG, den = 0.f; f32x4 o4 = {0.f, 0.f, 0.f, 0.f};
        const int jn = (dil == 1) ? i + 1 : 1;
#define AS_STEP(x4) do { float part = (lane < 32) ? (q4.x * (x4).x + q4.y * (x4).y) + (q4.z * (x4).z + q4.w * (x4).w) : 0.f; \
        part += shfl_xor_f(part, 1); part += shfl_xor_f(part, 2); part += shfl_xor_f(part, 4); part += shfl_xor_f(part, 8); \
        const float s_ = shfl_f(part, lane & 31); const float mn_ = fmaxf(mrun, s_); const float sc_ = expf(mrun - mn_), p_ = expf(s_ - mn_); \
        den = den * sc_ + p_; o4 = o4 * sc_ + (x4) * p_; mrun = mn_; } while (0)
        if (half == 0) { for (int j = 0; j < jn; ++j) { const f32x4 x4 = *(const LDSQ f32x4*)(NEW + (g * 4 + i - j * dil) * 256 + lane * 4); AS_STEP(x4); } }
        const int j0 = half == 0 ? jn : 65, j1 = half == 0 ? 65 : 129;
        for (int j = j0; j < j1; j += 16) { f32x4 xb[16];
#pragma unroll
            for (int u = 0; u < 16; ++u) { const int jj = (j + u < j1) ? j + u : j1 - 1; xb[u] = *(const f32x4*)(cache + (size_t)(lb + i - jj * dil) * 256 + lane * 4); }
#pragma unroll
            for (int u = 0; u < 16; ++u) if (j + u < j1) AS_STEP(xb[u]); }
#undef AS_STEP
        { LDSQ float* cm = CMB + ((g * 8 + w) * 64 + lane) * 6; cm[0] = mrun; cm[1] = den; cm[2] = o4.x; cm[3] = o4.y; cm[4] = o4.z; cm[5] = o4.w; }
    }
    SYNC();
    if (half == 0 && lane >= 32) {
#pragma unroll 1
        for (int g = 0; g < 3; ++g) { const LDSQ float* c1 = CMB + ((g * 8 + w) * 64 + lane) * 6; const LDSQ float* c2 = CMB + ((g * 8 + w + 4) * 64 + lane) * 6;
            const float m1 = c1[0], d1 = c1[1], m2 = c2[0], d2 = c2[1]; const f32x4 o1 = {c1[2], c1[3], c1[4], c1[5]}, o2 = {c2[2], c2[3], c2[4], c2[5]};
            const float mm = fmaxf(m1, m2), a1 = expf(m1 - mm), a2 = expf(m2 - mm); const float dt = d1 * a1 + d2 * a2; const f32x4 o = (o1 * a1 + o2 * a2) * (1.0f / dt);
            const int h2 = (lane >> 4) & 1, hh = 2 * g + h2;
            *(LDSQ f32x4*)(OS + i * 384 + hh * 64 + (lane & 15) * 4) = o; if ((lane & 15) == 0) LS[i * 6 + hh] = mm + logf(dt); } }
    SYNC();
    for (int p = 0; p < 3; ++p) { const int idx = C.tid + 512 * p, i2 = idx / 384, c = idx % 384, hh = c >> 6, g = hh >> 1, hp = hh & 1; const size_t m = M_P + 4 * b + i2;
        const float l0 = LS[i2 * 6 + hp], l1 = LS[i2 * 6 + 2 + hp], l2 = LS[i2 * 6 + 4 + hp]; const float mx = fmaxf(l0, fmaxf(l1, l2));
        const float e0 = expf(l0 - mx), e1 = expf(l1 - mx), e2 = expf(l2 - mx); const float alpha = (g == 0 ? e0 : g == 1 ? e1 : e2) / (e0 + e1 + e2);
        const float z = bf2f(U[m * NU + UC_CZ + c]);
        MIX[m * 1024 + 640 + c] = (bf16_t)f2bf(OS[i2 * 384 + c] * alpha * silu_f(z)); }
    SYNC();
}

DEVFN void merge_item(const Ctx& C, int item) {
    const bf16_t* U = WSP(bf16_t, WS_U); const bf16_t* OC = WSP(bf16_t, WS_OC); const float* LSE = WSP(float, WS_LSE); bf16_t* MIX = WSP(bf16_t, WS_MIX);
    for (int p = 0; p < 3; ++p) { const int idx = C.tid + 512 * p, rl = idx / 48, c = idx % 48; const size_t m = (size_t)item * 32 + rl;
        const int hh = c >> 3, g = hh >> 1, hp = hh & 1;
        const float l0 = LSE[m * 8 + hp], l1 = LSE[m * 8 + 2 + hp], l2 = LSE[m * 8 + 4 + hp]; const float mx = fmaxf(l0, fmaxf(l1, l2));
        const float e0 = expf(l0 - mx), e1 = expf(l1 - mx), e2 = expf(l2 - mx); const float alpha = (g == 0 ? e0 : g == 1 ? e1 : e2) / (e0 + e1 + e2);
        float o[8], z[8]; unpack8(*(const u32x4*)(OC + m * 384 + 8 * c), o); unpack8(*(const u32x4*)(U + m * NU + UC_CZ + 8 * c), z);
#pragma unroll
        for (int e = 0; e < 8; ++e) o[e] = o[e] * alpha * silu_f(z[e]);
        *(u32x4*)(MIX + m * 1024 + 640 + 8 * c) = pack8(o); }
}

constexpr int N_PREP = 1536, N_ATTP = 768, N_ATTS = 128, N_CONVA = 264;
#ifndef DBL
#define DBL 0
#endif
DEVFN void phase_mid(const Ctx& C0, int l, bool second = false) {
    if (!second || DBL == 3 || DBL == 4) { const Ctx C = relaunder(C0); for (int it = C.cu; it < N_PREP; it += C.ncu) gdn_prep_item(C, l, it); }
    if (!second || DBL == 3 || DBL == 5) { const Ctx C = relaunder(C0); for (int it = C.cu; it < N_ATTP; it += C.ncu) attn_prompt_unit(C, l, it); }
}
constexpr int N_SCAN = 48, N_GS = 96, N_MERGE = 512;
#define QUEUE_LOOP(qword, total, body) do { const Ctx C = relaunder(C0); for (;;) { \
        if (C.tid == 0) *(volatile LDSQ int*)(C.lds + LDS_QIDX) = (int)QUEUE_PULL(qword); SYNC(); const int it = *(volatile LDSQ int*)(C.lds + LDS_QIDX); SYNC(); \
        if (it >= (total)) break; body; } } while (0)
DEVFN void phase_scan(const Ctx& C0, int l, bool second = false) {
    const bool split = C0.ncu > N_SCAN;
    if ((C0.cu < N_SCAN || !split) && (!second || DBL == 8 || DBL == 9)) { const Ctx C = relaunder(C0); for (int u = C.cu; u < N_SCAN; u += C.ncu) gdn_scan_unit(C, l, u); }
    if ((C0.cu >= N_SCAN || !split) && (!second || DBL == 8 || DBL == 10)) { unsigned* qw = (unsigned*)(C0.wsp + WS_CTL) + CW_QUEUE + (l * 2 + (second ? 1 : 0)) * 4 * 64;
        QUEUE_LOOP(qw, N_ATTS, attn_sample_b(C, l, it));
        QUEUE_LOOP(qw + 64, N_GS, gdn_sample_item(C, l, it * 8 + C.wave, (LDSQ float*)(C.lds + C.wave * 512)));
        QUEUE_LOOP(qw + 128, N_CONVA, conv_a_item(C, l, it));
        QUEUE_LOOP(qw + 192, N_MERGE, merge_item(C, it)); }
}
constexpr int SG_A = 0  , SG_B = 18432  ;
struct SEpiU { bf16_t* U;
    DEVMFN void operator()(int row, int col, f32x4 v) const { *(u32x2*)(U + (size_t)(M_P + row) * NU + col) = pack4(v); } };
struct SEpiRes { const float* base; float* X; const float* gate0;
    DEVMFN void operator()(int row, int col, f32x4 v) const { const f32x4 bv = *(const f32x4*)(base + (size_t)row * 1024 + col), gv = *(const f32x4*)(gate0 + (size_t)(NBP + (row >> 2)) * NMOD + col);
        *(f32x4*)(X + (size_t)(M_P + row) * 1024 + col) = bv + (gv + 1.0f) * v; } };
template <class Epi> DEVFN void sgemm_unit(const Ctx& C, const bf16_t* A, const bf16_t* Bt, int tm, int tn, const Epi& E) {
    const int lane = C.lane, quad = lane >> 4, l15 = lane & 15, w = C.wave, wm = w & 1, wn = w >> 1;
    const int lr = C.tid >> 3, c8 = (C.tid & 7) * 8;
    const bf16_t* ga = A + (size_t)(64 * tm + lr) * 1024 + c8; const bf16_t* gb0 = Bt + (size_t)(128 * tn + lr) * 1024 + c8; const bf16_t* gb1 = gb0 + (size_t)64 * 1024;
    LDSQ bf16_t* As = (LDSQ bf16_t*)(C.lds + SG_A); LDSQ bf16_t* Bs = (LDSQ bf16_t*)(C.lds + SG_B);
    f32x4 acc[2][2];
#pragma unroll
    for (int mi = 0; mi < 2; ++mi)
#pragma unroll
        for (int ni = 0; ni < 2; ++ni) acc[mi][ni] = (f32x4){0.f, 0.f, 0.f, 0.f};
    u32x4 ra = *(const u32x4*)ga, rb0 = *(const u32x4*)gb0, rb1 = *(const u32x4*)gb1;
    *(LDSQ u32x4*)(As + lr * LDP + c8) = ra; *(LDSQ u32x4*)(Bs + lr * LDP + c8) = rb0; *(LDSQ u32x4*)(Bs + (64 + lr) * LDP + c8) = rb1;
    ra = *(const u32x4*)(ga + 64); rb0 = *(const u32x4*)(gb0 + 64); rb1 = *(const u32x4*)(gb1 + 64);
    SYNC();
#pragma unroll 1
    for (int c = 0; c < 16; ++c) {
        LDSQ bf16_t* Ac = As + (c & 1) * 4608; LDSQ bf16_t* Bc = Bs + (c & 1) * 9216;
        if (c + 1 < 16) { LDSQ bf16_t* An = As + ((c + 1) & 1) * 4608; LDSQ bf16_t* Bn = Bs + ((c + 1) & 1) * 9216;
            *(LDSQ u32x4*)(An + lr * LDP + c8) = ra; *(LDSQ u32x4*)(Bn + lr * LDP + c8) = rb0; *(LDSQ u32x4*)(Bn + (64 + lr) * LDP + c8) = rb1; }
        if (c + 2 < 16) { ra = *(const u32x4*)(ga + 64 * (c + 2)); rb0 = *(const u32x4*)(gb0 + 64 * (c + 2)); rb1 = *(const u32x4*)(gb1 + 64 * (c + 2)); }
#pragma unroll
        for (int s = 0; s < 2; ++s) { bf16x8 af[2], bfr[2];
#pragma unroll
            for (int mi = 0; mi < 2; ++mi) af[mi] = lds_frag(Ac, LDP, 32 * wm + 16 * mi + l15, 32 * s + 8 * quad);
#pragma unroll
            for (int ni = 0; ni < 2; ++ni) bfr[ni] = lds_frag(Bc, LDP, 32 * wn + 16 * ni + l15, 32 * s + 8 * quad);
#pragma unroll
            for (int mi = 0; mi < 2; ++mi)
#pragma unroll
                for (int ni = 0; ni < 2; ++ni) acc[mi][ni] = mfma16(bfr[ni], af[mi], acc[mi][ni]); }
        SYNC();
    }
#pragma unroll
    for (int mi = 0; mi < 2; ++mi)
#pragma unroll
        for (int ni = 0; ni < 2; ++ni) E(64 * tm + 32 * wm + 16 * mi + l15, 128 * tn + 32 * wn + 16 * ni + 4 * quad, acc[mi][ni]);
}
constexpr int NWAVES = 8;
constexpr int RING_BYTES = 131072, MISC_OFF = RING_BYTES + 320, LDS_BYTES = 147456;
constexpr int CW_BAR = 4096;
#ifndef DBL
#define DBL 0
#endif
#define GRID_BAR() xcd_barrier(bar)

__device__ __forceinline__ Ctx fresh_ctx(const Args* ap, LDSQ unsigned char* lds) {
    Ctx C; int tid = threadIdx.x; asm volatile("" : "+v"(tid));
    C.tid = tid; C.lane = tid & 63; C.wave = __builtin_amdgcn_readfirstlane(tid >> 6);
    C.ncu = gridDim.x; { const int bx = blockIdx.x; C.cu = (C.ncu % 8 == 0) ? (bx % 8) * (C.ncu / 8) + bx / 8 : bx; }
    C.lds = lds; C.a = ap; return C;
}
template <int L> __device__ __forceinline__ void layer_body(const Args* ap, LDSQ unsigned char* lds, const XcdBarrier& bar) {
        { const Ctx C = fresh_ctx(ap, lds); phase_norm(C, L); }
#if DBL == 1
        GRID_BAR(); { const Ctx C = fresh_ctx(ap, lds); phase_norm(C, L); }
#endif
        GRID_BAR();
        { const Ctx C = fresh_ctx(ap, lds);
            { const SEpiU SE{WSP(bf16_t, WS_U)};
                for (int u = C.cu; u < 256; u += C.ncu) sgemm_unit(C, WSP(bf16_t, WS_HN) + (size_t)M_P * 1024, WSP(bf16_t, WS_WIN) + (size_t)L * 4096 * 1024, u & 7, u >> 3, SE); }
            pg8::Gemm g{WSP(bf16_t, WS_HN), WSP(bf16_t, WS_WIN) + (size_t)L * 4096 * 1024, M_P, NU, 1024}; pg8::StaticOrder S; S.init(M_P, NU, C.ncu, (int)blockIdx.x);
            pg8::EpiU E{WSP(bf16_t, WS_U), NU};
            pg8::gemm_phase<pg8::EpiU, pg8::StaticOrder, true, true>(C.lds, g, S, E);
#if DBL == 2
            GRID_BAR(); pg8::gemm_phase<pg8::EpiU, pg8::StaticOrder, true, true>(C.lds, g, S, E);
#endif
        }
        GRID_BAR();
        { const Ctx C = fresh_ctx(ap, lds); phase_mid(C, L); }
#if DBL >= 3 && DBL <= 7
        GRID_BAR(); { const Ctx C = fresh_ctx(ap, lds); phase_mid(C, L, true); }
#endif
        GRID_BAR();
        { const Ctx C = fresh_ctx(ap, lds); phase_scan(C, L); }
#if DBL >= 8 && DBL <= 10
        GRID_BAR(); { const Ctx C = fresh_ctx(ap, lds); phase_scan(C, L, true); }
#endif
        GRID_BAR();
        { const Ctx C = fresh_ctx(ap, lds);
            const float* X = WSP(float, WS_X);
            { const SEpiRes SE{L == 0 ? C.x_sample : X + (size_t)M_P * 1024, WSP(float, WS_X), WSP(float, WS_MOD) + L * 3072 + 2048};
                for (int u = C.ncu - 1 - C.cu; u < 64; u += C.ncu) sgemm_unit(C, WSP(bf16_t, WS_MIX) + (size_t)M_P * 1024, WSP(bf16_t, WS_WOUT) + (size_t)L * 1024 * 1024, u & 7, u >> 3, SE); }
            pg8::Gemm g{WSP(bf16_t, WS_MIX), WSP(bf16_t, WS_WOUT) + (size_t)L * 1024 * 1024, M_P, 1024, 1024}; pg8::StaticOrder S; S.init(M_P, 1024, C.ncu, (int)blockIdx.x);
            pg8::EpiRes E{L == 0 ? C.x_prompt : X, L == 0 ? C.x_sample : X + (size_t)M_P * 1024, WSP(float, WS_X), WSP(float, WS_MOD) + L * 3072 + 2048};
#if DBL == 13
            { pg8::EpiRes E2 = E; E2.X = WSP(float, WS_U); pg8::gemm_phase<pg8::EpiRes, pg8::StaticOrder, true, true>(C.lds, g, S, E2); GRID_BAR(); }
#endif
            pg8::gemm_phase<pg8::EpiRes, pg8::StaticOrder, true, true>(C.lds, g, S, E);
        }
        GRID_BAR();
    }

__global__ void __launch_bounds__(NWAVES * 64, 2) mega_fwd(Args args) {
    extern __shared__ __attribute__((aligned(16))) unsigned char lds_raw[];
    Ctx C;
    C.lds = (LDSQ unsigned char*)lds_raw;
    C.tid = threadIdx.x; C.lane = C.tid & 63; C.wave = __builtin_amdgcn_readfirstlane(C.tid >> 6);
    C.ncu = gridDim.x; { const int bx = blockIdx.x; C.cu = (C.ncu % 8 == 0) ? (bx % 8) * (C.ncu / 8) + bx / 8 : bx; }
    C.a = &args;
    volatile LDSQ unsigned* MISC = (volatile LDSQ unsigned*)(C.lds + MISC_OFF);
    for (int u = C.tid; u < (LDS_BYTES - RING_BYTES) / 4; u += NWAVES * 64) ((LDSQ unsigned*)(C.lds + RING_BYTES))[u] = 0u;
    __syncthreads();
    unsigned* ctl = (unsigned*)(C.wsp + WS_CTL);
    XcdBarrier bar = xcd_barrier_post(ctl + CW_BAR, MISC + 8);

    phase_p0a(C);
#if DBL == 11
    GRID_BAR(); phase_p0a(C);
#endif
    GRID_BAR();
    {
        pg8::Gemm g{WSP(bf16_t, WS_CB), WSP(bf16_t, WS_WADA), 256, NMOD, 1024}; pg8::StaticOrder S; S.init(256, NMOD, C.ncu, (int)blockIdx.x);
        pg8::EpiMod E{WSP(float, WS_MOD), C.b_ada, C.b_ada_final};
        pg8::gemm_phase<pg8::EpiMod, pg8::StaticOrder, false, true>(C.lds, g, S, E);
#if DBL == 12
        GRID_BAR(); pg8::gemm_phase<pg8::EpiMod, pg8::StaticOrder, false, true>(C.lds, g, S, E);
#endif
    }
    GRID_BAR();
    layer_body<0>(&args, C.lds, bar); layer_body<1>(&args, C.lds, bar); layer_body<2>(&args, C.lds, bar); layer_body<3>(&args, C.lds, bar);
    { const Ctx C2 = fresh_ctx(&args, C.lds); phase_final(C2); }
#if DBL == 14
    { const Ctx C2 = fresh_ctx(&args, C.lds); phase_final(C2); }
#endif
}

extern "C" void kernel_launch(void* const* d_in, const int* in_sizes, int n_in, void* d_out, int out_size, void* d_ws, size_t ws_size, hipStream_t stream) {
    static int grid = 0;
    if (grid == 0) {
        if (n_in != 23 || out_size != (int)O_END || ws_size < WS_END) { fprintf(stderr, "kernel_launch: unexpected shapes: n_in %d out %d ws %zu\n", n_in, out_size, ws_size); grid = -1; return; }
        int dev = 0, cus = 0, per_cu = 0;
        if (hipGetDevice(&dev) != hipSuccess || hipDeviceGetAttribute(&cus, hipDeviceAttributeMultiprocessorCount, dev) != hipSuccess) { grid = -1; return; }
        if (hipFuncSetAttribute((const void*)mega_fwd, hipFuncAttributeMaxDynamicSharedMemorySize, LDS_BYTES) != hipSuccess) { fprintf(stderr, "kernel_launch: hipFuncSetAttribute failed\n"); grid = -1; return; }
        if (hipOccupancyMaxActiveBlocksPerMultiprocessor(&per_cu, (const void*)mega_fwd, NWAVES * 64, LDS_BYTES) != hipSuccess || per_cu < 1) { fprintf(stderr, "kernel_launch: occupancy query says %d\n", per_cu); }
        (void)hipGetLastError();
        grid = cus;
    }
    if (grid < 0) return;
    if (hipMemsetAsync((char*)d_ws + WS_CTL, 0, CTL_ZERO_BYTES, stream) != hipSuccess) return;
    Args ha{};
    for (int i = 0; i < 23; ++i) ha.in[i] = (const float*)d_in[i];
    ha.out_ = (float*)d_out; ha.ws_ = (unsigned char*)d_ws;
    hipLaunchKernelGGL(mega_fwd, dim3(grid), dim3(NWAVES * 64), LDS_BYTES, stream, ha);
}
```

Before: 2.103 ms.

## Pipeline DeltaNet scan with LDS DMA ring, fast math intrinsics, XCD-aware scan placement

Result: faster. 1.961 ms (-6.8%).

```diff
diff --git a/kernel.hip b/kernel.hip
--- a/kernel.hip
+++ b/kernel.hip
@@ -245,12 +245,26 @@
 DEVFN float bf_lo(unsigned u) { return __builtin_bit_cast(float, u << 16); }
 DEVFN float bf_hi(unsigned u) { return __builtin_bit_cast(float, u & 0xffff0000u); }
 DEVFN float bf2f(bf16_t h) { return __builtin_bit_cast(float, (unsigned)h << 16); }
+#ifdef HOST_EMU
 DEVFN unsigned f2bf(float f) { unsigned u = __builtin_bit_cast(unsigned, f); return (u + 0x7fffu + ((u >> 16) & 1u)) >> 16; }
 DEVFN unsigned pk2(float lo, float hi) { return f2bf(lo) | (f2bf(hi) << 16); }
+DEVFN float EXPF(float x) { return expf(x); }
+DEVFN float LOGF(float x) { return logf(x); }
+DEVFN float RCPF(float x) { return 1.0f / x; }
+DEVFN float RSQF(float x) { return 1.0f / sqrtf(x); }
+#else
+typedef __bf16 hwbf16x2 __attribute__((ext_vector_type(2)));
+DEVFN unsigned pk2(float lo, float hi) { const f32x2 v = {lo, hi}; const hwbf16x2 b = __builtin_convertvector(v, hwbf16x2); return __builtin_bit_cast(unsigned, b); }
+DEVFN unsigned f2bf(float f) { return pk2(f, 0.f) & 0xffffu; }
+DEVFN float EXPF(float x) { return __builtin_amdgcn_exp2f(x * 1.4426950408889634f); }
+DEVFN float LOGF(float x) { return __builtin_amdgcn_logf(x) * 0.6931471805599453f; }
+DEVFN float RCPF(float x) { return __builtin_amdgcn_rcpf(x); }
+DEVFN float RSQF(float x) { return __builtin_amdgcn_rsqf(x); }
+#endif
 DEVFN void unpack8(u32x4 v, float* f) { f[0] = bf_lo(v.x); f[1] = bf_hi(v.x); f[2] = bf_lo(v.y); f[3] = bf_hi(v.y); f[4] = bf_lo(v.z); f[5] = bf_hi(v.z); f[6] = bf_lo(v.w); f[7] = bf_hi(v.w); }
 DEVFN u32x4 pack8(const float* f) { u32x4 v; v.x = pk2(f[0], f[1]); v.y = pk2(f[2], f[3]); v.z = pk2(f[4], f[5]); v.w = pk2(f[6], f[7]); return v; }
-DEVFN float silu_f(float x) { return x / (1.f + expf(-x)); }
-DEVFN float sigmoid_f(float x) { return 1.f / (1.f + expf(-x)); }
+DEVFN float silu_f(float x) { return x * RCPF(1.f + EXPF(-x)); }
+DEVFN float sigmoid_f(float x) { return RCPF(1.f + EXPF(-x)); }
 DEVFN float softplus_f(float x) { return x > 20.f ? x : log1pf(expf(x)); }
 
 struct Args { const float* in[23]; float* out_; unsigned char* ws_; };
@@ -284,7 +298,8 @@
 #define b_ada_final a->in[22]
 #define outp a->out_
 #define wsp a->ws_
-constexpr int LDS_QIDX = 131072 + 320 + 64;
+constexpr int LDS_MISC = 158208;
+constexpr int LDS_QIDX = LDS_MISC + 320 + 64;
 constexpr int CW_QUEUE = 32768;
 #define WSP(T, off) ((T*)(C.wsp + (off)))
 #define LAS __attribute__((address_space(3)))
@@ -369,6 +384,10 @@
 }
 DEVFN float FMA_OP(float a, float b, float c) { float r; asm("v_fma_f32 %0, %1, %2, %3" : "=v"(r) : "v"(a), "v"(b), "v"(c)); return r; }
 #define QUEUE_PULL(p) __hip_atomic_fetch_add((p), 1u, __ATOMIC_RELAXED, __HIP_MEMORY_SCOPE_AGENT)
+#define VM_DRAIN() asm volatile("s_waitcnt vmcnt(0)" ::: "memory")
+#define VM_WAIT_N(n) asm volatile("s_waitcnt vmcnt(" #n ")" ::: "memory")
+#define RAW_SYNC() do { asm volatile("s_waitcnt lgkmcnt(0)" ::: "memory"); __builtin_amdgcn_s_barrier(); asm volatile("" ::: "memory"); } while (0)
+#define DMA16(gptr, ldsbase, lane) __builtin_amdgcn_global_load_lds((const unsigned*)(gptr), (LDSQ unsigned*)(ldsbase), 16, 0, 0)
 DEVFN float wave_sum(float v) {
 #pragma unroll
     for (int o = 1; o < 64; o <<= 1) v += shfl_xor_f(v, o);
@@ -436,7 +455,7 @@
         f32x4 v[4]; float s = 0.f;
 #pragma unroll
         for (int j = 0; j < 4; ++j) { v[j] = xr[64 * j]; s += (v[j].x * v[j].x + v[j].y * v[j].y) + (v[j].z * v[j].z + v[j].w * v[j].w); }
-        const float rstd = 1.f / sqrtf(wave_sum(s) * (1.f / 1024.f) + 1e-6f);
+        const float rstd = RSQF(wave_sum(s) * (1.f / 1024.f) + 1e-6f);
 #pragma unroll
         for (int j = 0; j < 4; ++j) { const f32x4 w = nw[64 * j], sh = ((const f32x4*)mod)[64 * j + C.lane], sc = ((const f32x4*)(mod + 1024))[64 * j + C.lane];
             v[j] = v[j] * rstd * w * (sc + 1.0f) + sh; }
@@ -462,7 +481,7 @@
         f32x4 v[4]; float s = 0.f;
 #pragma unroll
         for (int j = 0; j < 4; ++j) { v[j] = xr[64 * j]; s += (v[j].x * v[j].x + v[j].y * v[j].y) + (v[j].z * v[j].z + v[j].w * v[j].w); }
-        const float rstd = 1.f / sqrtf(wave_sum(s) * (1.f / 1024.f) + 1e-6f);
+        const float rstd = RSQF(wave_sum(s) * (1.f / 1024.f) + 1e-6f);
         f32x4* o = (f32x4*)(C.outp + (m < M_P ? O_YP + (size_t)m * 1024 : O_YS + (size_t)(m - M_P) * 1024)) + C.lane;
 #pragma unroll
         for (int j = 0; j < 4; ++j) { const f32x4 w = nw[64 * j], sh = ((const f32x4*)mod)[64 * j + C.lane], sc = ((const f32x4*)(mod + 1024))[64 * j + C.lane];
@@ -548,11 +567,11 @@
     for (int e = 0; e < 8; ++e) { q[e] = silu_f(q[e]); k[e] = silu_f(k[e]); v[e] = silu_f(v[e]); sq += q[e] * q[e]; sk += k[e] * k[e]; }
     sq += shfl_xor_f(sq, 1); sq += shfl_xor_f(sq, 2); sq += shfl_xor_f(sq, 4);
     sk += shfl_xor_f(sk, 1); sk += shfl_xor_f(sk, 2); sk += shfl_xor_f(sk, 4);
-    const float rq = 0.125f / sqrtf(sq + 1e-6f), rk = 1.0f / sqrtf(sk + 1e-6f);
+    const float rq = 0.125f * RSQF(sq + 1e-6f), rk = RSQF(sk + 1e-6f);
 #pragma unroll
     for (int e = 0; e < 8; ++e) { q[e] *= rq; k[e] *= rk; }
     if (cg == 0) { const float ga = AB[row * 16 + h], gb = AB[row * 16 + 6 + h];
-        gl[i] = -expf(C.a_log[l * 6 + h]) * softplus_f(ga + C.dt_bias[l * 6 + h]); betal[i] = sigmoid_f(gb); }
+        gl[i] = -EXPF(C.a_log[l * 6 + h]) * softplus_f(ga + C.dt_bias[l * 6 + h]); betal[i] = sigmoid_f(gb); }
     for (int e = C.tid; e < 2 * 64 * LDP / 2; e += 512) ((LDSQ unsigned*)Tr)[e] = 0u;
     SYNC();
     if (wave == 0) { float x = gl[lane];
@@ -561,7 +580,7 @@
         gcl[lane] = x; }
     SYNC();
     const float gci = gcl[i], glast = gcl[63], bi = betal[i];
-    const float egc = expf(gci), ekd = expf(glast - gci);
+    const float egc = EXPF(gci), ekd = EXPF(glast - gci);
     {
         float tq[8];
 #pragma unroll
@@ -587,8 +606,8 @@
         const int jc = 16 * jt + l15; const float gj = gcl[jc];
 #pragma unroll
         for (int r = 0; r < 4; ++r) { const int ir = 16 * it + 4 * quad + r; const float gi = gcl[ir];
-            if (type == 0) { const float val = (ir > jc) ? betal[ir] * acc[r] * expf(gi - gj) : 0.f; Lf[ir * 68 + jc] = val; Lb[ir * LDP + jc] = (bf16_t)f2bf(val); }
-            else { const float val = (ir >= jc) ? acc[r] * expf(gi - gj) : 0.f; Am[ir * LDP + inv_perm(jc)] = (bf16_t)f2bf(val); } }
+            if (type == 0) { const float val = (ir > jc) ? betal[ir] * acc[r] * EXPF(gi - gj) : 0.f; Lf[ir * 68 + jc] = val; Lb[ir * LDP + jc] = (bf16_t)f2bf(val); }
+            else { const float val = (ir >= jc) ? acc[r] * EXPF(gi - gj) : 0.f; Am[ir * LDP + inv_perm(jc)] = (bf16_t)f2bf(val); } }
     }
     SYNC();
     if (wave == 0) { const int blk = quad, c = l15; float x[16];
@@ -641,90 +660,86 @@
         *(u32x4*)(gWm + r * 64 + c8) = *(const LDSQ u32x4*)(Wm + r * LDP + c8);
         *(u32x4*)(gAm + r * 64 + c8) = *(const LDSQ u32x4*)(Am + r * LDP + c8);
         *(u32x4*)(gKDt + r * 64 + c8) = *(const LDSQ u32x4*)(KDt + r * LDP + c8);
-        if (C.tid == 0) WSP(float, WS_GSC)[item] = expf(glast); }
-    SYNC();
-}
-
-constexpr int SB_A = 0, SB_ABUF = 46080  , SB_O = 92160  , SB_OBUF = 17408, SB_DEC = 126976  ;
-DEVFN void scan_ld(u32x4 (&r)[10], const unsigned char* cbase, int lt) {
-#pragma unroll
-    for (int k = 0; k < 10; ++k) r[k] = *(const u32x4*)(cbase + (size_t)(lt + 256 * k) * 16);
-}
-DEVFN void scan_st(const u32x4 (&r)[10], LDSQ unsigned char* abuf, int lt) {
-#pragma unroll
-    for (int k = 0; k < 10; ++k) { const int p = lt + 256 * k, mat = p >> 9, row = (p & 511) >> 3, c8 = p & 7; *(LDSQ u32x4*)(abuf + mat * 9216 + row * 144 + c8 * 16) = r[k]; }
-}
-DEVFN void scan_zld(u32x4 (&z)[2], const bf16_t* U, int b, int h, int n, int lw, int lane) {
-    const size_t m = (size_t)b * 2048 + 64 * n + 16 * lw + (lane >> 2); const bf16_t* zp = U + m * NU + UC_BZ + h * 64 + 16 * (lane & 3);
-    z[0] = *(const u32x4*)zp; z[1] = *(const u32x4*)(zp + 8);
-}
-DEVFN void scan_epi(const Ctx& C, const u32x4 (&z)[2], const LDSQ float* obuf, const float (&nw)[16], int b, int h, int n, int lw, int lane) {
+        if (C.tid == 0) WSP(float, WS_GSC)[item] = EXPF(glast); }
+    SYNC();
+}
+
+constexpr int SB_RING = 0, SB_RBUF = 40960, SB_Z = 122880, SB_ZBUF = 8192, SB_O = 139264, SB_OBUF = 9216, SB_DEC = 157696, SB_END = 158080;
+DEVFN int sw_off(int row, int col) { return row * 64 + ((((col >> 3) ^ row) & 7) << 3) + (col & 7); }
+DEVFN bf16x8 sw_frag(const LDSQ bf16_t* base, int row, int col) { return *(const LDSQ bf16x8*)(base + sw_off(row, col)); }
+DEVFN void scan_dma_chunk(const unsigned char* cbase, LDSQ unsigned char* rbuf, int w, int lane) {
+    const int row = 8 * w + (lane >> 3), c = (lane & 7) ^ (lane >> 3);
+#pragma unroll
+    for (int j = 0; j < 5; ++j) DMA16(cbase + j * 8192 + row * 128 + c * 16, rbuf + j * 8192 + w * 1024, lane);
+}
+DEVFN void scan_dma_z(const bf16_t* Uz, int n, LDSQ unsigned char* zbuf, int rg, int lane) {
+    const int row = 8 * rg + (lane >> 3), c = (lane & 7) ^ (lane >> 3);
+    DMA16((const unsigned char*)(Uz + (size_t)(64 * n + row) * NU) + c * 16, zbuf + rg * 1024, lane);
+}
+DEVFN void scan_epi(const Ctx& C, const bf16_t* Uz, LDSQ unsigned char* zbuf, const LDSQ bf16_t* obuf, const LDSQ float* nw, int b, int h, int n, bool next_z, int lw, int lane) {
     const int row = 16 * lw + (lane >> 2), c0 = 16 * (lane & 3); float o[16], zf[16]; float ss = 0.f;
-#pragma unroll
-    for (int q = 0; q < 4; ++q) { const f32x4 v = *(const LDSQ f32x4*)(obuf + row * 68 + c0 + 4 * q); o[4 * q] = v.x; o[4 * q + 1] = v.y; o[4 * q + 2] = v.z; o[4 * q + 3] = v.w; ss += (v.x * v.x + v.y * v.y) + (v.z * v.z + v.w * v.w); }
+    unpack8(*(const LDSQ u32x4*)(obuf + row * LDP + c0), o); unpack8(*(const LDSQ u32x4*)(obuf + row * LDP + c0 + 8), o + 8);
+    unpack8(*(const LDSQ u32x4*)((const LDSQ bf16_t*)zbuf + sw_off(row, c0)), zf); unpack8(*(const LDSQ u32x4*)((const LDSQ bf16_t*)zbuf + sw_off(row, c0 + 8)), zf + 8);
+    WAVE_LDS_FENCE();
+    if (next_z) { scan_dma_z(Uz, n + 2, zbuf, 2 * lw, lane); scan_dma_z(Uz, n + 2, zbuf, 2 * lw + 1, lane); }
+#pragma unroll
+    for (int e = 0; e < 16; ++e) ss += o[e] * o[e];
     ss += shfl_xor_f(ss, 1); ss += shfl_xor_f(ss, 2);
-    const float rstd = 1.0f / sqrtf(ss * (1.f / 64.f) + 1e-6f);
-    unpack8(z[0], zf); unpack8(z[1], zf + 8);
+    const float rstd = RSQF(ss * (1.f / 64.f) + 1e-6f);
 #pragma unroll
     for (int e = 0; e < 16; ++e) o[e] = o[e] * rstd * nw[e] * silu_f(zf[e]);
     bf16_t* mp = WSP(bf16_t, WS_MIX) + ((size_t)b * 2048 + 64 * n + row) * 1024 + 256 + h * 64 + c0;
     *(u32x4*)mp = pack8(o); *(u32x4*)(mp + 8) = pack8(o + 8);
 }
-DEVFN void scan_compute(LDSQ unsigned char* abuf, LDSQ float* obuf, f32x4 (&S)[4], float dec, int w, int quad, int l15) {
-    const LDSQ bf16_t* Wm = (const LDSQ bf16_t*)abuf; const LDSQ bf16_t* QG = Wm + 4608; const LDSQ bf16_t* Am = Wm + 2 * 4608; const LDSQ bf16_t* KD = Wm + 3 * 4608; const LDSQ bf16_t* Ut = Wm + 4 * 4608;
+DEVFN void scan_compute(const LDSQ unsigned char* rbuf, LDSQ bf16_t* obuf, f32x4 (&S)[4], float dec, int w, int quad, int l15) {
+    const LDSQ bf16_t* Wm = (const LDSQ bf16_t*)rbuf; const LDSQ bf16_t* QG = Wm + 4096; const LDSQ bf16_t* Am = Wm + 2 * 4096; const LDSQ bf16_t* KD = Wm + 3 * 4096; const LDSQ bf16_t* Ut = Wm + 4 * 4096;
     const bf16x8 bS0 = acc_pair_frag(S[0], S[1]), bS1 = acc_pair_frag(S[2], S[3]);
     f32x4 vn[4];
 #pragma unroll
     for (int it = 0; it < 4; ++it) { f32x4 acc = {0.f, 0.f, 0.f, 0.f};
-        acc = mfma16(lds_frag(Wm, LDP, 16 * it + l15, 8 * quad), bS0, acc); acc = mfma16(lds_frag(Wm, LDP, 16 * it + l15, 32 + 8 * quad), bS1, acc);
-        const u32x2 u2 = *(const LDSQ u32x2*)(Ut + (16 * w + l15) * LDP + 16 * it + 4 * quad);
+        acc = mfma16(sw_frag(Wm, 16 * it + l15, 8 * quad), bS0, acc); acc = mfma16(sw_frag(Wm, 16 * it + l15, 32 + 8 * quad), bS1, acc);
+        const u32x2 u2 = *(const LDSQ u32x2*)(Ut + sw_off(16 * w + l15, 16 * it + 4 * quad));
         vn[it] = (f32x4){bf_lo(u2.x), bf_hi(u2.x), bf_lo(u2.y), bf_hi(u2.y)} - acc; }
     const bf16x8 bV0 = acc_pair_frag(vn[0], vn[1]), bV1 = acc_pair_frag(vn[2], vn[3]);
 #pragma unroll
     for (int kt = 0; kt < 4; ++kt) { f32x4 acc = S[kt] * dec;
-        acc = mfma16(lds_frag(KD, LDP, 16 * kt + l15, 8 * quad), bV0, acc); acc = mfma16(lds_frag(KD, LDP, 16 * kt + l15, 32 + 8 * quad), bV1, acc);
+        acc = mfma16(sw_frag(KD, 16 * kt + l15, 8 * quad), bV0, acc); acc = mfma16(sw_frag(KD, 16 * kt + l15, 32 + 8 * quad), bV1, acc);
         S[kt] = acc; }
 #pragma unroll
     for (int it = 0; it < 4; ++it) { f32x4 acc = {0.f, 0.f, 0.f, 0.f};
-        acc = mfma16(lds_frag(QG, LDP, 16 * it + l15, 8 * quad), bS0, acc); acc = mfma16(lds_frag(QG, LDP, 16 * it + l15, 32 + 8 * quad), bS1, acc);
-        acc = mfma16(lds_frag(Am, LDP, 16 * it + l15, 8 * quad), bV0, acc); acc = mfma16(lds_frag(Am, LDP, 16 * it + l15, 32 + 8 * quad), bV1, acc);
-#pragma unroll
-        for (int r = 0; r < 4; ++r) obuf[(16 * it + 4 * quad + r) * 68 + 16 * w + l15] = acc[r]; }
+        acc = mfma16(sw_frag(QG, 16 * it + l15, 8 * quad), bS0, acc); acc = mfma16(sw_frag(QG, 16 * it + l15, 32 + 8 * quad), bS1, acc);
+        acc = mfma16(sw_frag(Am, 16 * it + l15, 8 * quad), bV0, acc); acc = mfma16(sw_frag(Am, 16 * it + l15, 32 + 8 * quad), bV1, acc);
+#pragma unroll
+        for (int r = 0; r < 4; ++r) obuf[(16 * it + 4 * quad + r) * LDP + 16 * w + l15] = (bf16_t)f2bf(acc[r]); }
 }
 DEVFN void gdn_scan_unit(const Ctx& C, int l, int unit) {
     const int b = unit / 6, h = unit % 6;
     const int lane = C.lane, quad = lane >> 4, l15 = lane & 15, w = C.wave;
-    const bf16_t* U = WSP(bf16_t, WS_U);
+    const bf16_t* Uz = WSP(bf16_t, WS_U) + (size_t)b * 2048 * NU + UC_BZ + h * 64;
     const unsigned char* g0 = C.wsp + WS_GDN + (size_t)unit * 32 * GDN_CHUNK_BYTES;
-    LDSQ unsigned char* A0 = C.lds + SB_A; LDSQ float* O0 = (LDSQ float*)(C.lds + SB_O); LDSQ float* decl = (LDSQ float*)(C.lds + SB_DEC);
+    LDSQ unsigned char* R0 = C.lds + SB_RING; LDSQ unsigned char* Z0 = C.lds + SB_Z; LDSQ bf16_t* O0 = (LDSQ bf16_t*)(C.lds + SB_O); LDSQ float* decl = (LDSQ float*)(C.lds + SB_DEC);
     const bool comp = w < 4; const int lw = w & 3, lt = C.tid & 255;
     f32x4 S[4];
 #pragma unroll
     for (int kt = 0; kt < 4; ++kt) S[kt] = (f32x4){0.f, 0.f, 0.f, 0.f};
-    u32x4 ra[10], ze[2], zo[2]; float nw[16];
-    if (!comp) {
-#pragma unroll
-        for (int e = 0; e < 16; ++e) nw[e] = C.gdn_norm_w[l * 64 + 16 * (lane & 3) + e];
-        if (lt < 32) decl[lt] = WSP(float, WS_GSC)[unit * 32 + lt];
-        scan_ld(ra, g0, lt); scan_st(ra, A0, lt); scan_ld(ra, g0 + GDN_CHUNK_BYTES, lt);
-    }
-    SYNC();
+    LDSQ float* nwl = decl + 32; const LDSQ float* nw = nwl + 16 * (lane & 3);
+    if (!comp) { if (lt < 32) decl[lt] = WSP(float, WS_GSC)[unit * 32 + lt]; else if (lt < 96) nwl[lt - 32] = C.gdn_norm_w[l * 64 + lt - 32]; }
+    VM_DRAIN();
+    scan_dma_chunk(g0, R0, w, lane); scan_dma_chunk(g0 + GDN_CHUNK_BYTES, R0 + SB_RBUF, w, lane);
+    if (!comp) { scan_dma_z(Uz, 0, Z0, 2 * lw, lane); scan_dma_z(Uz, 0, Z0, 2 * lw + 1, lane); }
+    VM_DRAIN(); RAW_SYNC();
 #pragma unroll 1
-    for (int n = 0; n < 32; n += 2) {
-        if (comp) scan_compute(A0, O0, S, decl[n], w, quad, l15);
-        else { scan_st(ra, A0 + SB_ABUF, lt);
-            if (n + 2 < 32) scan_ld(ra, g0 + (size_t)(n + 2) * GDN_CHUNK_BYTES, lt);
-            scan_zld(ze, U, b, h, n, lw, lane);
-            if (n > 0) scan_epi(C, zo, O0 + SB_OBUF / 4, nw, b, h, n - 1, lw, lane); }
-        SYNC();
-        if (comp) scan_compute(A0 + SB_ABUF, O0 + SB_OBUF / 4, S, decl[n + 1], w, quad, l15);
-        else { if (n + 2 < 32) scan_st(ra, A0, lt);
-            if (n + 3 < 32) scan_ld(ra, g0 + (size_t)(n + 3) * GDN_CHUNK_BYTES, lt);
-            scan_zld(zo, U, b, h, n + 1, lw, lane);
-            scan_epi(C, ze, O0, nw, b, h, n, lw, lane); }
-        SYNC();
-    }
-    if (!comp) scan_epi(C, zo, O0 + SB_OBUF / 4, nw, b, h, 31, lw, lane);
+    for (int n = 0; n < 32; ++n) {
+        const bool more = n + 2 < 32;
+        if (more) scan_dma_chunk(g0 + (size_t)(n + 2) * GDN_CHUNK_BYTES, R0 + ((n + 2) % 3) * SB_RBUF, w, lane);
+        if (comp) { scan_compute(R0 + (n % 3) * SB_RBUF, O0 + (n & 1) * (SB_OBUF / 2), S, decl[n], w, quad, l15);
+            if (more) VM_WAIT_N(5); else VM_DRAIN(); }
+        else { if (n > 0) scan_epi(C, Uz, Z0 + ((n - 1) & 1) * SB_ZBUF, O0 + ((n - 1) & 1) * (SB_OBUF / 2), nw, b, h, n - 1, n + 1 < 32, lw, lane);
+            else { scan_dma_z(Uz, 1, Z0 + SB_ZBUF, 2 * lw, lane); scan_dma_z(Uz, 1, Z0 + SB_ZBUF, 2 * lw + 1, lane); }
+            if (more) VM_WAIT_N(9); else VM_DRAIN(); }
+        RAW_SYNC();
+    }
+    if (!comp) scan_epi(C, Uz, Z0 + SB_ZBUF, O0 + SB_OBUF / 2, nw, b, h, 31, false, lw, lane);
     else { float* og = C.outp + O_GP + ((size_t)(l * NBP + b) * 6 + h) * 4096;
 #pragma unroll
         for (int kt = 0; kt < 4; ++kt)
@@ -755,16 +770,16 @@
                 if (c == 0) qv[i] = y; else if (c == 1) kv[i] = y; else vv[i] = y; } }
     }
 #pragma unroll
-    for (int i = 0; i < 4; ++i) { const float sq = wave_sum(qv[i] * qv[i]), sk = wave_sum(kv[i] * kv[i]); qv[i] *= 0.125f / sqrtf(sq + 1e-6f); kv[i] *= 1.0f / sqrtf(sk + 1e-6f); }
+    for (int i = 0; i < 4; ++i) { const float sq = wave_sum(qv[i] * qv[i]), sk = wave_sum(kv[i] * kv[i]); qv[i] *= 0.125f * RSQF(sq + 1e-6f); kv[i] *= RSQF(sk + 1e-6f); }
     float S[64];
     const float* s0 = C.st_gdn + ((size_t)(l * NBS + b) * 6 + h) * 4096 + d;
 #pragma unroll
     for (int dk = 0; dk < 64; ++dk) S[dk] = s0[dk * 64];
-    const float alog = -expf(C.a_log[l * 6 + h]), dtb = C.dt_bias[l * 6 + h], nw = C.gdn_norm_w[l * 64 + d];
+    const float alog = -EXPF(C.a_log[l * 6 + h]), dtb = C.dt_bias[l * 6 + h], nw = C.gdn_norm_w[l * 64 + d];
 #pragma unroll 1
     for (int i = 0; i < 4; ++i) {
         const float g = alog * softplus_f(AB[(size_t)(m0 + i) * 16 + h] + dtb), beta = sigmoid_f(AB[(size_t)(m0 + i) * 16 + 6 + h]);
-        const float eg = expf(g);
+        const float eg = EXPF(g);
         float qi = qv[0], ki = kv[0], vi = vv[0];
 #pragma unroll
         for (int j = 1; j < 4; ++j) { qi = (i == j) ? qv[j] : qi; ki = (i == j) ? kv[j] : ki; vi = (i == j) ? vv[j] : vi; }
@@ -782,7 +797,7 @@
             S[d0] = FMA_OP(eg, S[d0], ka.x * vn); S[d0 + 1] = FMA_OP(eg, S[d0 + 1], ka.y * vn); S[d0 + 2] = FMA_OP(eg, S[d0 + 2], ka.z * vn); S[d0 + 3] = FMA_OP(eg, S[d0 + 3], ka.w * vn);
             o0 = FMA_OP(qa.x, S[d0], o0); o1 = FMA_OP(qa.y, S[d0 + 1], o1); o2 = FMA_OP(qa.z, S[d0 + 2], o2); o3 = FMA_OP(qa.w, S[d0 + 3], o3); }
         const float o = (o0 + o1) + (o2 + o3);
-        const float ssq = wave_sum(o * o); const float rstd = 1.0f / sqrtf(ssq * (1.f / 64.f) + 1e-6f);
+        const float ssq = wave_sum(o * o); const float rstd = RSQF(ssq * (1.f / 64.f) + 1e-6f);
         const float z = bf2f(U[(size_t)(m0 + i) * NU + UC_BZ + h * 64 + d]);
         MIX[(size_t)(m0 + i) * 1024 + 256 + h * 64 + d] = (bf16_t)f2bf(o * rstd * nw * silu_f(z));
     }
@@ -860,7 +875,7 @@
 #pragma unroll
     for (int kt = 0; kt < 9; ++kt)
 #pragma unroll
-        for (int rr = 0; rr < 4; ++rr) { const float p = st[kt][rr] > -1e29f ? expf(st[kt][rr] - mx) : 0.f; st[kt][rr] = p; den += p; }
+        for (int rr = 0; rr < 4; ++rr) { const float p = st[kt][rr] > -1e29f ? EXPF(st[kt][rr] - mx) : 0.f; st[kt][rr] = p; den += p; }
     den += shfl_xor_f(den, 16); den += shfl_xor_f(den, 32);
     const float inv = 1.0f / den;
     const int tq = (128 * n + qi) * dil + r; const size_t mrow = (size_t)b * 2048 + tq;
@@ -875,7 +890,7 @@
             const u32x4 au = {alo.x, alo.y, ahi.x, ahi.y};
             acc = mfma16(__builtin_bit_cast(bf16x8, au), __builtin_bit_cast(bf16x8, bu), acc); }
         *(u32x2*)(OC + mrow * 384 + hh * 64 + 16 * dt + 4 * quad) = pack4(acc * inv); }
-    if (quad == 0) LSE[mrow * 8 + hh] = mx + logf(den);
+    if (quad == 0) LSE[mrow * 8 + hh] = mx + LOGF(den);
     SYNC();
 }
 
@@ -911,7 +926,7 @@
         const int jn = (dil == 1) ? i + 1 : 1;
 #define AS_STEP(x4) do { float part = (lane < 32) ? (q4.x * (x4).x + q4.y * (x4).y) + (q4.z * (x4).z + q4.w * (x4).w) : 0.f; \
         part += shfl_xor_f(part, 1); part += shfl_xor_f(part, 2); part += shfl_xor_f(part, 4); part += shfl_xor_f(part, 8); \
-        const float s_ = shfl_f(part, lane & 31); const float mn_ = fmaxf(mrun, s_); const float sc_ = expf(mrun - mn_), p_ = expf(s_ - mn_); \
+        const float s_ = shfl_f(part, lane & 31); const float mn_ = fmaxf(mrun, s_); const float sc_ = EXPF(mrun - mn_), p_ = EXPF(s_ - mn_); \
         den = den * sc_ + p_; o4 = o4 * sc_ + (x4) * p_; mrun = mn_; } while (0)
         if (half == 0) { for (int j = 0; j < jn; ++j) { const f32x4 x4 = *(const LDSQ f32x4*)(NEW + (g * 4 + i - j * dil) * 256 + lane * 4); AS_STEP(x4); } }
         const int j0 = half == 0 ? jn : 65, j1 = half == 0 ? 65 : 129;
@@ -928,13 +943,13 @@
 #pragma unroll 1
         for (int g = 0; g < 3; ++g) { const LDSQ float* c1 = CMB + ((g * 8 + w) * 64 + lane) * 6; const LDSQ float* c2 = CMB + ((g * 8 + w + 4) * 64 + lane) * 6;
             const float m1 = c1[0], d1 = c1[1], m2 = c2[0], d2 = c2[1]; const f32x4 o1 = {c1[2], c1[3], c1[4], c1[5]}, o2 = {c2[2], c2[3], c2[4], c2[5]};
-            const float mm = fmaxf(m1, m2), a1 = expf(m1 - mm), a2 = expf(m2 - mm); const float dt = d1 * a1 + d2 * a2; const f32x4 o = (o1 * a1 + o2 * a2) * (1.0f / dt);
+            const float mm = fmaxf(m1, m2), a1 = EXPF(m1 - mm), a2 = EXPF(m2 - mm); const float dt = d1 * a1 + d2 * a2; const f32x4 o = (o1 * a1 + o2 * a2) * (1.0f / dt);
             const int h2 = (lane >> 4) & 1, hh = 2 * g + h2;
-            *(LDSQ f32x4*)(OS + i * 384 + hh * 64 + (lane & 15) * 4) = o; if ((lane & 15) == 0) LS[i * 6 + hh] = mm + logf(dt); } }
+            *(LDSQ f32x4*)(OS + i * 384 + hh * 64 + (lane & 15) * 4) = o; if ((lane & 15) == 0) LS[i * 6 + hh] = mm + LOGF(dt); } }
     SYNC();
     for (int p = 0; p < 3; ++p) { const int idx = C.tid + 512 * p, i2 = idx / 384, c = idx % 384, hh = c >> 6, g = hh >> 1, hp = hh & 1; const size_t m = M_P + 4 * b + i2;
         const float l0 = LS[i2 * 6 + hp], l1 = LS[i2 * 6 + 2 + hp], l2 = LS[i2 * 6 + 4 + hp]; const float mx = fmaxf(l0, fmaxf(l1, l2));
-        const float e0 = expf(l0 - mx), e1 = expf(l1 - mx), e2 = expf(l2 - mx); const float alpha = (g == 0 ? e0 : g == 1 ? e1 : e2) / (e0 + e1 + e2);
+        const float e0 = EXPF(l0 - mx), e1 = EXPF(l1 - mx), e2 = EXPF(l2 - mx); const float alpha = (g == 0 ? e0 : g == 1 ? e1 : e2) / (e0 + e1 + e2);
         const float z = bf2f(U[m * NU + UC_CZ + c]);
         MIX[m * 1024 + 640 + c] = (bf16_t)f2bf(OS[i2 * 384 + c] * alpha * silu_f(z)); }
     SYNC();
@@ -945,7 +960,7 @@
     for (int p = 0; p < 3; ++p) { const int idx = C.tid + 512 * p, rl = idx / 48, c = idx % 48; const size_t m = (size_t)item * 32 + rl;
         const int hh = c >> 3, g = hh >> 1, hp = hh & 1;
         const float l0 = LSE[m * 8 + hp], l1 = LSE[m * 8 + 2 + hp], l2 = LSE[m * 8 + 4 + hp]; const float mx = fmaxf(l0, fmaxf(l1, l2));
-        const float e0 = expf(l0 - mx), e1 = expf(l1 - mx), e2 = expf(l2 - mx); const float alpha = (g == 0 ? e0 : g == 1 ? e1 : e2) / (e0 + e1 + e2);
+        const float e0 = EXPF(l0 - mx), e1 = EXPF(l1 - mx), e2 = EXPF(l2 - mx); const float alpha = (g == 0 ? e0 : g == 1 ? e1 : e2) / (e0 + e1 + e2);
         float o[8], z[8]; unpack8(*(const u32x4*)(OC + m * 384 + 8 * c), o); unpack8(*(const u32x4*)(U + m * NU + UC_CZ + 8 * c), z);
 #pragma unroll
         for (int e = 0; e < 8; ++e) o[e] = o[e] * alpha * silu_f(z[e]);
@@ -957,7 +972,9 @@
 #define DBL 0
 #endif
 DEVFN void phase_mid(const Ctx& C0, int l, bool second = false) {
-    if (!second || DBL == 3 || DBL == 4) { const Ctx C = relaunder(C0); for (int it = C.cu; it < N_PREP; it += C.ncu) gdn_prep_item(C, l, it); }
+    if (!second || DBL == 3 || DBL == 4) { const Ctx C = relaunder(C0);
+        if (C.ncu == 256) { const int xcd = C.cu >> 5, j = C.cu & 31; for (int k = 0; k < 6; ++k) gdn_prep_item(C, l, (xcd + 8 * k) * 32 + j); }
+        else for (int it = C.cu; it < N_PREP; it += C.ncu) gdn_prep_item(C, l, it); }
     if (!second || DBL == 3 || DBL == 5) { const Ctx C = relaunder(C0); for (int it = C.cu; it < N_ATTP; it += C.ncu) attn_prompt_unit(C, l, it); }
 }
 constexpr int N_SCAN = 48, N_GS = 96, N_MERGE = 512;
@@ -966,8 +983,10 @@
         if (it >= (total)) break; body; } } while (0)
 DEVFN void phase_scan(const Ctx& C0, int l, bool second = false) {
     const bool split = C0.ncu > N_SCAN;
-    if ((C0.cu < N_SCAN || !split) && (!second || DBL == 8 || DBL == 9)) { const Ctx C = relaunder(C0); for (int u = C.cu; u < N_SCAN; u += C.ncu) gdn_scan_unit(C, l, u); }
-    if ((C0.cu >= N_SCAN || !split) && (!second || DBL == 8 || DBL == 10)) { unsigned* qw = (unsigned*)(C0.wsp + WS_CTL) + CW_QUEUE + (l * 2 + (second ? 1 : 0)) * 4 * 64;
+    const bool xl = C0.ncu == 256; const bool is_scan = xl ? (C0.cu & 31) < 6 : (C0.cu < N_SCAN || !split);
+    if (is_scan && (!second || DBL == 8 || DBL == 9)) { const Ctx C = relaunder(C0);
+        if (xl) gdn_scan_unit(C, l, (C.cu >> 5) + 8 * (C.cu & 31)); else for (int u = C.cu; u < N_SCAN; u += C.ncu) gdn_scan_unit(C, l, u); }
+    if ((xl ? !is_scan : (C0.cu >= N_SCAN || !split)) && (!second || DBL == 8 || DBL == 10)) { unsigned* qw = (unsigned*)(C0.wsp + WS_CTL) + CW_QUEUE + (l * 2 + (second ? 1 : 0)) * 4 * 64;
         QUEUE_LOOP(qw, N_ATTS, attn_sample_b(C, l, it));
         QUEUE_LOOP(qw + 64, N_GS, gdn_sample_item(C, l, it * 8 + C.wave, (LDSQ float*)(C.lds + C.wave * 512)));
         QUEUE_LOOP(qw + 128, N_CONVA, conv_a_item(C, l, it));
@@ -1017,7 +1036,7 @@
         for (int ni = 0; ni < 2; ++ni) E(64 * tm + 32 * wm + 16 * mi + l15, 128 * tn + 32 * wn + 16 * ni + 4 * quad, acc[mi][ni]);
 }
 constexpr int NWAVES = 8;
-constexpr int RING_BYTES = 131072, MISC_OFF = RING_BYTES + 320, LDS_BYTES = 147456;
+constexpr int RING_BYTES = LDS_MISC, MISC_OFF = RING_BYTES + 320, LDS_BYTES = 159744;
 constexpr int CW_BAR = 4096;
 #ifndef DBL
 #define DBL 0
```
